# Kernel tuning notes

Hardware: AMD Instinct MI355X
Metric: run time of the kernel (lower is better)

Reference implementation:

```python
"""Hybrid bidirectional encoder trunk: DEPTH layers, each with parallel head groups (Hymba style).

Per layer (sandwich RMSNorm around every sub-layer, post-norm output added to the residual):
  x += 0.5 * post( SwiGLU_1( pre(x) ) )                      # macaron half-step FFN
  x +=       post( W_out [ A | B | C ]( pre(x) @ W_in ) )      # parallel token mixers
  x += 0.5 * post( SwiGLU_2( pre(x) ) )                      # macaron half-step FFN
  A: windowed GQA (+-128 tokens), learned per-head sink logit, shared T5 relative bias, banded blocks
  B: bidirectional HGRN2 (state expansion, lower-bounded forget gates, chunkwise), gated RMSNorm output
  C: global GQA with per-head QK-RMSNorm and 2-D axial rotary over the (t // GRID_W, t % GRID_W) grid,
     swept in 128-query blocks
Inputs: x (BATCH, SEQ, D_MODEL) float32 plus per-layer stacked weights.  Output: (BATCH, SEQ, D_MODEL).
"""
import math
import jax, jax.numpy as jnp
from jax import lax
import numpy as np

D_MODEL = 2048
BATCH = 1
SEQ = 8192
DEPTH = 4

HEAD_DIM = 64
A_HEADS = 12
A_KV_HEADS = 4
WINDOW = 128
A_BLOCK = 128
B_HEADS = 4
B_DK = 128
B_DV = 128
B_CHUNK = 16
C_HEADS = 12
C_KV_HEADS = 4
C_BLOCK = 128
ROPE_THETA = 10000.0
GRID_W = 64
REL_BUCKETS = 32
REL_MAX_DIST = 128
D_FF = 5632
EPS = 1e-6
NEG = -1e30

A_Q = A_HEADS * HEAD_DIM
A_KV = A_KV_HEADS * HEAD_DIM
B_W = B_HEADS * B_DK
B_VW = B_HEADS * B_DV
C_Q = C_HEADS * HEAD_DIM
C_KV = C_KV_HEADS * HEAD_DIM
IN_SPLITS = [A_Q, A_KV, A_KV, B_W, B_W, B_W, B_VW, B_VW, C_Q, C_KV, C_KV]
D_IN = sum(IN_SPLITS)
D_MIX = A_Q + B_VW + C_Q


def rms_norm(x, w):
    xf = x.astype(jnp.float32)
    y = xf * lax.rsqrt(jnp.mean(xf * xf, axis=-1, keepdims=True) + EPS)
    return (y * w.astype(jnp.float32)).astype(x.dtype)


def swiglu(x, wg, wu, wd):
    return (jax.nn.silu(x @ wg) * (x @ wu)) @ wd


def t5_bucket(rel):
    """Bidirectional T5 bucket of rel = key_pos - query_pos (int32)."""
    nb = REL_BUCKETS // 2
    max_exact = nb // 2
    n = jnp.abs(rel)
    nf = jnp.maximum(n, 1).astype(jnp.float32)
    large = max_exact + (jnp.log(nf / max_exact) / math.log(REL_MAX_DIST / max_exact)
                         * (nb - max_exact)).astype(jnp.int32)
    large = jnp.minimum(large, nb - 1)
    return jnp.where(rel > 0, nb, 0) + jnp.where(n < max_exact, n, large)


def axial_rope_tables(L):
    rows = L // GRID_W
    half = HEAD_DIM // 2
    inv = 1.0 / (ROPE_THETA ** (jnp.arange(0, half, 2, dtype=jnp.float32) / half))
    nf = inv.shape[0]
    row_ang = jnp.arange(rows, dtype=jnp.float32)[:, None] * inv
    col_ang = jnp.arange(GRID_W, dtype=jnp.float32)[:, None] * inv
    ang = jnp.concatenate([jnp.broadcast_to(row_ang[:, None, :], (rows, GRID_W, nf)),
                           jnp.broadcast_to(col_ang[None, :, :], (rows, GRID_W, nf))], axis=-1)
    ang = ang.reshape(L, 2 * nf)
    return jnp.cos(ang), jnp.sin(ang)


def apply_rope(x, cos, sin):
    xf = x.astype(jnp.float32).reshape(*x.shape[:-1], HEAD_DIM // 2, 2)
    x0, x1 = xf[..., 0], xf[..., 1]
    c = cos[None, :, None, :]
    s = sin[None, :, None, :]
    out = jnp.stack([x0 * c - x1 * s, x0 * s + x1 * c], axis=-1).reshape(x.shape)
    return out.astype(x.dtype)


def band_windows(t):
    B_, L = t.shape[0], t.shape[1]
    nb = L // A_BLOCK
    tp = jnp.pad(t, ((0, 0), (A_BLOCK, A_BLOCK), (0, 0), (0, 0)))
    tp = tp.reshape(B_, nb + 2, A_BLOCK, *t.shape[2:])
    return jnp.concatenate([tp[:, :-2], tp[:, 1:-1], tp[:, 2:]], axis=2)


def windowed_attention(q, k, v, sink, bias, valid):
    B_, L, _ = q.shape
    nb = L // A_BLOCK
    G = A_HEADS // A_KV_HEADS
    qb = q.reshape(B_, nb, A_BLOCK, A_KV_HEADS, G, HEAD_DIM)
    kw = band_windows(k.reshape(B_, L, A_KV_HEADS, HEAD_DIM))
    vw = band_windows(v.reshape(B_, L, A_KV_HEADS, HEAD_DIM))
    s = jnp.einsum('bnqkgd,bnskd->bnkgqs', qb, kw,
                   preferred_element_type=jnp.float32) * (HEAD_DIM ** -0.5)
    s = jnp.where(valid[None, :, None, None], s + bias, NEG)
    sink_col = jnp.broadcast_to(sink.astype(jnp.float32).reshape(A_KV_HEADS, G, 1, 1),
                                s.shape[:-1] + (1,))
    p = jax.nn.softmax(jnp.concatenate([s, sink_col], axis=-1), axis=-1)[..., :-1]
    o = jnp.einsum('bnkgqs,bnskd->bnqkgd', p.astype(v.dtype), vw)
    return o.reshape(B_, L, A_Q)


def chunked_linear_recurrence(q, k, v, log_f):
    """S_t = diag(f_t) S_{t-1} + k_t v_t^T ; o_t = S_t^T q_t, chunkwise.
    q,k,log_f: [B,L,H,DK]; v: [B,L,H,DV] -> o: [B,L,H,DV] float32."""
    B_, L, H, _ = q.shape
    n = L // B_CHUNK

    def chunks(a):
        return a.astype(jnp.float32).reshape(B_, n, B_CHUNK, H, a.shape[-1]).transpose(1, 0, 3, 2, 4)

    qc, kc, vc, gc = chunks(q), chunks(k), chunks(v), chunks(log_f)
    b = jnp.cumsum(gc, axis=-2)
    tri = jnp.tril(jnp.ones((B_CHUNK, B_CHUNK), dtype=bool))
    diff = jnp.where(tri[:, :, None], b[..., :, None, :] - b[..., None, :, :], -jnp.inf)
    att = jnp.einsum('nbhtc,nbhsc,nbhtsc->nbhts', qc, kc, jnp.exp(diff))
    intra = jnp.einsum('nbhts,nbhsv->nbhtv', att, vc)
    b_last = b[..., -1, :]
    chunk_kv = jnp.einsum('nbhsc,nbhsv->nbhcv', kc * jnp.exp(b_last[..., None, :] - b), vc)

    def step(S, inp):
        decay, kv = inp
        return decay[..., None] * S + kv, S

    S0 = jnp.zeros((B_, H, q.shape[-1], v.shape[-1]), jnp.float32)
    _, S_prev = lax.scan(step, S0, (jnp.exp(b_last), chunk_kv))
    inter = jnp.einsum('nbhtc,nbhcv->nbhtv', qc * jnp.exp(b), S_prev)
    return (intra + inter).transpose(1, 0, 3, 2, 4).reshape(B_, L, H, v.shape[-1])


def hgrn2_bidir(q_raw, zf, zb, i_raw, g_raw, lb, gnorm_w):
    B_, L, _ = q_raw.shape
    q = jax.nn.silu(q_raw).reshape(B_, L, B_HEADS, B_DK)
    v = i_raw.reshape(B_, L, B_HEADS, B_DV)

    def gates(z, lbd):
        z = z.astype(jnp.float32)
        lbd = lbd.astype(jnp.float32)
        log_f = jnp.logaddexp(jnp.log(lbd), jnp.log1p(-lbd) + jax.nn.log_sigmoid(z))
        kk = (1.0 - lbd) * jax.nn.sigmoid(-z)
        return (kk.reshape(B_, L, B_HEADS, B_DK), log_f.reshape(B_, L, B_HEADS, B_DK))

    kf, gf = gates(zf, lb[0])
    kb, gb = gates(zb, lb[1])
    o_fwd = chunked_linear_recurrence(q, kf, v, gf)
    flip = lambda a: jnp.flip(a, axis=1)
    o_bwd = flip(chunked_linear_recurrence(flip(q), flip(kb), flip(v), flip(gb)))
    o = rms_norm(o_fwd + o_bwd, gnorm_w) * jax.nn.silu(
        g_raw.astype(jnp.float32).reshape(B_, L, B_HEADS, B_DV))
    return o.reshape(B_, L, B_VW).astype(q_raw.dtype)


def axial_attention(q, k, v, qk_w, cos, sin):
    B_, L, _ = q.shape
    nb = L // C_BLOCK
    G = C_HEADS // C_KV_HEADS
    q = apply_rope(rms_norm(q.reshape(B_, L, C_HEADS, HEAD_DIM), qk_w[0]), cos, sin)
    k = apply_rope(rms_norm(k.reshape(B_, L, C_KV_HEADS, HEAD_DIM), qk_w[1]), cos, sin)
    v = v.reshape(B_, L, C_KV_HEADS, HEAD_DIM)
    qb = q.reshape(B_, nb, C_BLOCK, C_KV_HEADS, G, HEAD_DIM).transpose(1, 0, 2, 3, 4, 5)

    def block(qblk):
        s = jnp.einsum('bqkgd,bskd->bkgqs', qblk, k,
                       preferred_element_type=jnp.float32) * (HEAD_DIM ** -0.5)
        p = jax.nn.softmax(s, axis=-1)
        return jnp.einsum('bkgqs,bskd->bqkgd', p.astype(v.dtype), v)

    o = lax.map(block, qb)
    return o.transpose(1, 0, 2, 3, 4, 5).reshape(B_, L, C_Q)


def token_mix(h, w_in, w_out, sink, qk_w, lb, gnorm_w, bias, valid, cos, sin):
    proj = h @ w_in
    cuts = [int(c) for c in np.cumsum(IN_SPLITS)[:-1]]
    aq, ak, av, bq, bzf, bzb, bi, bg, cq, ck, cv = jnp.split(proj, cuts, axis=-1)
    ya = windowed_attention(aq, ak, av, sink, bias, valid)
    yb = hgrn2_bidir(bq, bzf, bzb, bi, bg, lb, gnorm_w)
    yc = axial_attention(cq, ck, cv, qk_w, cos, sin)
    return jnp.concatenate([ya, yb, yc], axis=-1) @ w_out


def setup_inputs(seed: int = 0) -> dict:
    key = jax.random.key(seed)
    ks = jax.random.split(key, 16)
    f32 = jnp.float32

    def nrm(k, shape, scale):
        return jax.random.normal(k, shape, f32) * scale

    return {
        "x": nrm(ks[0], (BATCH, SEQ, D_MODEL), 1.0),
        "w_in": nrm(ks[1], (DEPTH, D_MODEL, D_IN), D_MODEL ** -0.5),
        "w_out": nrm(ks[2], (DEPTH, D_MIX, D_MODEL), D_MIX ** -0.5),
        "ffn1_gate": nrm(ks[3], (DEPTH, D_MODEL, D_FF), D_MODEL ** -0.5),
        "ffn1_up": nrm(ks[4], (DEPTH, D_MODEL, D_FF), D_MODEL ** -0.5),
        "ffn1_down": nrm(ks[5], (DEPTH, D_FF, D_MODEL), D_FF ** -0.5),
        "ffn2_gate": nrm(ks[6], (DEPTH, D_MODEL, D_FF), D_MODEL ** -0.5),
        "ffn2_up": nrm(ks[7], (DEPTH, D_MODEL, D_FF), D_MODEL ** -0.5),
        "ffn2_down": nrm(ks[8], (DEPTH, D_FF, D_MODEL), D_FF ** -0.5),
        "norm_w": 1.0 + nrm(ks[9], (DEPTH, 6, D_MODEL), 0.02),
        "sink_logits": nrm(ks[10], (DEPTH, A_HEADS), 0.5),
        "qk_norm_w": 1.0 + nrm(ks[11], (DEPTH, 2, HEAD_DIM), 0.02),
        "hgrn_lb": nrm(ks[12], (DEPTH, 2, B_W), 0.1),
        "hgrn_norm_w": 1.0 + nrm(ks[13], (DEPTH, B_DV), 0.02),
        "rel_bias": nrm(ks[14], (REL_BUCKETS, A_HEADS), 0.1),
    }


def reference(x, w_in, w_out, ffn1_gate, ffn1_up, ffn1_down, ffn2_gate, ffn2_up, ffn2_down,
              norm_w, sink_logits, qk_norm_w, hgrn_lb, hgrn_norm_w, rel_bias):
    B_, L, _ = x.shape
    nb = L // A_BLOCK
    G = A_HEADS // A_KV_HEADS
    qi = jnp.arange(A_BLOCK)[:, None]
    sj = jnp.arange(3 * A_BLOCK)[None, :]
    rel = sj - A_BLOCK - qi
    band = jnp.abs(rel) <= WINDOW
    key_abs = (jnp.arange(nb)[:, None] - 1) * A_BLOCK + jnp.arange(3 * A_BLOCK)[None, :]
    in_range = (key_abs >= 0) & (key_abs < L)
    valid = band[None] & in_range[:, None, :]
    bias = rel_bias.astype(jnp.float32)[t5_bucket(rel)]
    bias = bias.transpose(2, 0, 1).reshape(A_KV_HEADS, G, A_BLOCK, 3 * A_BLOCK)
    cos, sin = axial_rope_tables(L)
    lb_c = jnp.cumsum(jax.nn.softmax(hgrn_lb.astype(jnp.float32), axis=0), axis=0)
    lbs = lb_c - lb_c[0:1]
    for l in range(DEPTH):
        h = rms_norm(x, norm_w[l, 0])
        x = x + 0.5 * rms_norm(swiglu(h, ffn1_gate[l], ffn1_up[l], ffn1_down[l]), norm_w[l, 1])
        h = rms_norm(x, norm_w[l, 2])
        y = token_mix(h, w_in[l], w_out[l], sink_logits[l], qk_norm_w[l], lbs[l],
                      hgrn_norm_w[l], bias, valid, cos, sin)
        x = x + rms_norm(y, norm_w[l, 3])
        h = rms_norm(x, norm_w[l, 4])
        x = x + 0.5 * rms_norm(swiglu(h, ffn2_gate[l], ffn2_up[l], ffn2_down[l]), norm_w[l, 5])
    return x
```

## Files before the change

### kernel.hip

```cpp
#include <hip/hip_runtime.h>
#include <hip/hip_bf16.h>
#include <cstdio>
#include <cstdint>
#include <cmath>
namespace pg8 {
#define PG8_LAS __attribute__((address_space(3)))
typedef unsigned short bf16_t;
typedef short bf16x8 __attribute__((ext_vector_type(8)));
typedef float f32x4 __attribute__((ext_vector_type(4)));
typedef unsigned u32x4 __attribute__((ext_vector_type(4)));
constexpr int BM = 256, BK = 64, HALF = 128, HTB = HALF * BK * 2  , STAGE_BYTES = 8 * HTB, NXCD = 8, WGM = 8;

__host__ __device__ __forceinline__ int lds_byte(int r, int c) { const int st = (r >> 4) * 2 + (c >> 5), rr = r & 15, cc = c & 31, ob = rr * 64 + cc * 2; return st * 1024 + (ob ^ (((ob >> 9) & 1) << 5)); }
__host__ __device__ __forceinline__ void stage_rc(int b, int& R, int& C) { const int st = b / 1024, sb = b % 1024, swz = sb ^ (((sb >> 9) & 1) << 5); R = (st >> 1) * 16 + swz / 64; C = (st & 1) * 32 + (swz % 64) / 2; }
__host__ __device__ __forceinline__ int perm32(int rho) { const int n = rho >> 4, i = rho & 15; return 8 * (i >> 2) + 4 * n + (i & 3); }

struct Unit { int pm, pn; };
struct Gemm { const bf16_t* A; const bf16_t* Bt; int M, N, K; };

struct StaticOrder {
    int nM, nN, nwg, G, c;
    __host__ __device__ void init(int M, int N, int G_, int c_) { nM = M / BM; nN = N / BM; nwg = nM * nN; G = G_; c = c_; }
    __host__ __device__ bool next(int i, Unit& u) const {
        const long L = (long)i * G + c; if (L >= nwg) return false;
        int wgid = (int)L; { const int q = nwg / NXCD, r = nwg % NXCD, xcd = wgid % NXCD, off = wgid / NXCD; wgid = (xcd < r ? xcd * (q + 1) : r * (q + 1) + (xcd - r) * q) + off; }
        const int nig = WGM * nN, gid = wgid / nig, fm = gid * WGM, gsz = (nM - fm) < WGM ? (nM - fm) : WGM;
        u.pm = fm + ((wgid % nig) % gsz); u.pn = (wgid % nig) / gsz; return true;
    }
    __device__ __forceinline__ void a_ready(const Unit&) const {}
    __device__ __forceinline__ void done(const Unit&) const {}
};

__device__ __forceinline__ unsigned cvt_pk_bf16(float lo, float hi) { unsigned r; asm volatile("v_cvt_pk_bf16_f32 %0, %1, %2" : "=v"(r) : "v"(lo), "v"(hi)); return r; }
typedef float f32x2 __attribute__((ext_vector_type(2)));
constexpr float LOG2E = 1.4426950408889634f;
constexpr float QSCALE = 0.125f * 1.4426950408889634f;
__device__ __forceinline__ float sigmoid_f(float x) { return __builtin_amdgcn_rcpf(1.0f + __builtin_amdgcn_exp2f(-LOG2E * x)); }

struct EpiF32 {
    static constexpr bool PERM = false, AFTER_DRAIN = false;
    float* C; int ldc;
    __device__ __forceinline__ void operator()(const f32x4 (&acc)[2][2][4][2], const Unit& u, int wr, int wc, int fr, int fq) const {
        const int row0 = u.pm * BM + wr * 64 + fr, col0 = u.pn * BM + wc * 32 + 4 * fq;
#pragma unroll
        for (int ai = 0; ai < 2; ++ai)
#pragma unroll
            for (int m = 0; m < 4; ++m) { float* rowp = C + (size_t)(row0 + ai * HALF + m * 16) * ldc + col0;
#pragma unroll
                for (int bj = 0; bj < 2; ++bj)
#pragma unroll
                    for (int n = 0; n < 2; ++n) *(f32x4*)(rowp + bj * HALF + n * 16) = acc[ai][bj][m][n]; }
    }
};

struct EpiSwiGLU {
    static constexpr bool PERM = true, AFTER_DRAIN = false;
    bf16_t* O; int ldc;
    __device__ __forceinline__ void operator()(const f32x4 (&acc)[2][2][4][2], const Unit& u, int wr, int wc, int fr, int fq) const {
        const int row0 = u.pm * BM + wr * 64 + fr, col0 = u.pn * HALF + wc * 32 + 8 * fq;
#pragma unroll
        for (int ai = 0; ai < 2; ++ai)
#pragma unroll
            for (int m = 0; m < 4; ++m) { bf16_t* rowp = O + (size_t)(row0 + ai * HALF + m * 16) * ldc + col0;
                float o[8];
#pragma unroll
                for (int n = 0; n < 2; ++n)
#pragma unroll
                    for (int i = 0; i < 4; ++i) { const float g = acc[ai][0][m][n][i], up = acc[ai][1][m][n][i]; o[4 * n + i] = g * sigmoid_f(g) * up; }
                u32x4 w; w.x = cvt_pk_bf16(o[0], o[1]); w.y = cvt_pk_bf16(o[2], o[3]); w.z = cvt_pk_bf16(o[4], o[5]); w.w = cvt_pk_bf16(o[6], o[7]);
                *(u32x4*)rowp = w; }
    }
};

struct EpiWin {
    static constexpr bool PERM = true, AFTER_DRAIN = false;
    bf16_t *AQ, *AK, *AV, *CQ, *CK, *CV;
    float *BQ, *KF, *FF, *KB, *FB, *BI, *SG;
    const float* lb;
    const float* qkw;
    const float* rtab; const float* ctab;
    __device__ __forceinline__ void operator()(const f32x4 (&acc)[2][2][4][2], const Unit& u, int wr, int wc, int fr, int fq) const {
        const int pn = u.pn, row0 = u.pm * BM + wr * 64 + fr, cl = wc * 32 + 8 * fq;
        if (pn < 5 || pn == 19) {
            bf16_t* base; int ldc, colt; float sc = 1.f;
            if (pn < 3) { base = AQ; ldc = 768; colt = pn * 256; sc = QSCALE; } else if (pn == 3) { base = AK; ldc = 256; colt = 0; } else if (pn == 4) { base = AV; ldc = 256; colt = 0; } else { base = CV; ldc = 256; colt = 0; }
#pragma unroll
            for (int ai = 0; ai < 2; ++ai)
#pragma unroll
                for (int m = 0; m < 4; ++m) { bf16_t* rowp = base + (size_t)(row0 + ai * HALF + m * 16) * ldc + colt + cl;
#pragma unroll
                    for (int bj = 0; bj < 2; ++bj) { const f32x4 v0 = acc[ai][bj][m][0] * sc, v1 = acc[ai][bj][m][1] * sc;
                        u32x4 w; w.x = cvt_pk_bf16(v0[0], v0[1]); w.y = cvt_pk_bf16(v0[2], v0[3]); w.z = cvt_pk_bf16(v1[0], v1[1]); w.w = cvt_pk_bf16(v1[2], v1[3]);
                        *(u32x4*)(rowp + bj * HALF) = w; } }
        } else if (pn < 15) {
            const int sec = (pn - 5) >> 1, colt = ((pn - 5) & 1) * 256;
            float* o1 = sec == 0 ? BQ : sec == 1 ? KF : sec == 2 ? KB : sec == 3 ? BI : SG;
            float* o2 = sec == 1 ? FF : FB;
            const float* lbp = lb + (sec == 2 ? 512 : 0);
#pragma unroll
            for (int bj = 0; bj < 2; ++bj) {
                const int col = colt + bj * HALF + cl;
                f32x4 lv0 = (f32x4){0.f, 0.f, 0.f, 0.f}, lv1 = lv0;
                if (sec == 1 || sec == 2) { lv0 = *(const f32x4*)(lbp + col); lv1 = *(const f32x4*)(lbp + col + 4); }
#pragma unroll
                for (int ai = 0; ai < 2; ++ai)
#pragma unroll
                    for (int m = 0; m < 4; ++m) { const size_t off = (size_t)(row0 + ai * HALF + m * 16) * 512 + col;
                        const f32x4 a0 = acc[ai][bj][m][0], a1 = acc[ai][bj][m][1];
                        if (sec == 0 || sec == 4) { f32x4 r0, r1;
#pragma unroll
                            for (int i = 0; i < 4; ++i) { r0[i] = a0[i] * sigmoid_f(a0[i]); r1[i] = a1[i] * sigmoid_f(a1[i]); }
                            *(f32x4*)(o1 + off) = r0; *(f32x4*)(o1 + off + 4) = r1;
                        } else if (sec == 3) { *(f32x4*)(o1 + off) = a0; *(f32x4*)(o1 + off + 4) = a1;
                        } else { f32x4 k0, k1, f0, f1;
#pragma unroll
                            for (int i = 0; i < 4; ++i) { const float s0 = sigmoid_f(a0[i]), s1 = sigmoid_f(a1[i]), n0 = sigmoid_f(-a0[i]), n1 = sigmoid_f(-a1[i]);
                                f0[i] = lv0[i] + (1.f - lv0[i]) * s0; f1[i] = lv1[i] + (1.f - lv1[i]) * s1; k0[i] = (1.f - lv0[i]) * n0; k1[i] = (1.f - lv1[i]) * n1; }
                            *(f32x4*)(o1 + off) = k0; *(f32x4*)(o1 + off + 4) = k1; *(f32x4*)(o2 + off) = f0; *(f32x4*)(o2 + off + 4) = f1; } }
            }
        } else {
            const bool isq = pn < 18; bf16_t* base = isq ? CQ : CK; const int ldc = isq ? 768 : 256, head = (isq ? (pn - 15) * 4 : 0) + wc;
            const float* w = qkw + (isq ? 0 : 64); const float sc = isq ? QSCALE : 1.f;
            f32x4 wv[2][2];
#pragma unroll
            for (int bj = 0; bj < 2; ++bj)
#pragma unroll
                for (int n = 0; n < 2; ++n) wv[bj][n] = *(const f32x4*)(w + 32 * bj + 8 * fq + 4 * n) * sc;
#pragma unroll
            for (int ai = 0; ai < 2; ++ai)
#pragma unroll
                for (int m = 0; m < 4; ++m) { const int row = row0 + ai * HALF + m * 16;
                    float ss = 0.f;
#pragma unroll
                    for (int bj = 0; bj < 2; ++bj)
#pragma unroll
                        for (int n = 0; n < 2; ++n) { const f32x4 x = acc[ai][bj][m][n]; ss += (x[0] * x[0] + x[1] * x[1]) + (x[2] * x[2] + x[3] * x[3]); }
                    ss += __shfl_xor(ss, 16); ss += __shfl_xor(ss, 32);
                    const float r = 1.0f / sqrtf(ss * (1.0f / 64.0f) + 1e-6f);
                    bf16_t* rowp = base + (size_t)row * ldc + head * 64 + 8 * fq;
#pragma unroll
                    for (int bj = 0; bj < 2; ++bj) { const float* tab = bj == 0 ? rtab + (size_t)(row >> 6) * 32 : ctab + (size_t)(row & 63) * 32;
                        float o[8];
#pragma unroll
                        for (int n = 0; n < 2; ++n) { const f32x4 x = acc[ai][bj][m][n] * r * wv[bj][n]; const f32x4 cs = *(const f32x4*)(tab + (4 * fq + 2 * n) * 2);
                            o[4 * n + 0] = x[0] * cs[0] - x[1] * cs[1]; o[4 * n + 1] = x[0] * cs[1] + x[1] * cs[0];
                            o[4 * n + 2] = x[2] * cs[2] - x[3] * cs[3]; o[4 * n + 3] = x[2] * cs[3] + x[3] * cs[2]; }
                        u32x4 wd; wd.x = cvt_pk_bf16(o[0], o[1]); wd.y = cvt_pk_bf16(o[2], o[3]); wd.z = cvt_pk_bf16(o[4], o[5]); wd.w = cvt_pk_bf16(o[6], o[7]);
                        *(u32x4*)(rowp + 32 * bj) = wd; } }
        }
    }
};
template <class Epi, class Sched, bool ALIGN_EPI = false, bool SP2 = false>
__device__ __forceinline__ void gemm_phase(PG8_LAS unsigned char* lds, const Gemm g, const Sched& S, const Epi& E) {
    int tid_l = threadIdx.x; asm volatile("" : "+v"(tid_l)); const int tid = tid_l, wid = __builtin_amdgcn_readfirstlane(tid >> 6), lane = tid & 63, wr = wid >> 2, wc = wid & 3, fr = lane & 15, fq = lane >> 4;
    const int K = g.K, nt = K / BK;
    unsigned voffA[2], voffB[2];
#pragma unroll
    for (int i = 0; i < 2; ++i) { int R, C; stage_rc(tid * 16 + i * 8192, R, C); const int Rb = Epi::PERM ? ((R & ~31) + perm32(R & 31)) : R;
        voffA[i] = (unsigned)(R * K + C) * 2u; voffB[i] = (unsigned)(Rb * K + C) * 2u; }
    const size_t kstep = (size_t)(BK * 2);
    const size_t hstep = (size_t)HALF * K * 2;
    const size_t tstep = 2 * hstep;
    const unsigned ldsw = (unsigned)wid * 1024u;
    const int aoff = lds_byte(wr * 64 + fr, fq * 8), boff = lds_byte(wc * 32 + fr, fq * 8);
#define PG8_SA(b, h) (((b) * 2 + (h)) * HTB)
#define PG8_SB(b, h) ((4 + (b) * 2 + (h)) * HTB)
#define PG8_STAGE(bufoff, gbase, voff) do { _Pragma("unroll") for (int _i = 0; _i < 2; ++_i) \
        __builtin_amdgcn_global_load_lds((const unsigned*)((const char*)(gbase) + (voff)[_i]), (PG8_LAS unsigned*)(lds + (bufoff) + ldsw + _i * 8192), 16, 0, 0); } while (0)
#define PG8_LDA(dst, b, h) do { _Pragma("unroll") for (int m = 0; m < 4; ++m) _Pragma("unroll") for (int k = 0; k < 2; ++k) dst[m][k] = *(const PG8_LAS bf16x8*)(lds + PG8_SA(b, h) + aoff + m * 2048 + k * 1024); } while (0)
#define PG8_LDB(dst, b, h) do { _Pragma("unroll") for (int n = 0; n < 2; ++n) _Pragma("unroll") for (int k = 0; k < 2; ++k) dst[n][k] = *(const PG8_LAS bf16x8*)(lds + PG8_SB(b, h) + boff + n * 2048 + k * 1024); } while (0)
#define PG8_MMA(ai, bj, At, Bt) do { __builtin_amdgcn_s_setprio(1); _Pragma("unroll") for (int m = 0; m < 4; ++m) _Pragma("unroll") for (int n = 0; n < 2; ++n) _Pragma("unroll") for (int k = 0; k < 2; ++k) \
        acc[ai][bj][m][n] = __builtin_amdgcn_mfma_f32_16x16x32_bf16(Bt[n][k], At[m][k], acc[ai][bj][m][n], 0, 0, 0); __builtin_amdgcn_s_setprio(0); } while (0)
#define PG8_WAIT_V(n) asm volatile("s_waitcnt vmcnt(" #n ")" ::: "memory")
#define PG8_WAIT_L(n) asm volatile("s_waitcnt lgkmcnt(" #n ")" ::: "memory")
#define PG8_BAR __builtin_amdgcn_s_barrier()
#define PG8_SCHED __builtin_amdgcn_sched_barrier(0)
    Unit cur, nxt; int ui = 0;
    if (!S.next(0, cur)) return;
    f32x4 acc[2][2][4][2];
#pragma unroll
    for (int a = 0; a < 2; ++a)
#pragma unroll
        for (int b = 0; b < 2; ++b)
#pragma unroll
            for (int m = 0; m < 4; ++m)
#pragma unroll
                for (int n = 0; n < 2; ++n) acc[a][b][m][n] = (f32x4){0.f, 0.f, 0.f, 0.f};
    bf16x8 At[4][2], B0[2][2], B1[2][2];
    const char* cA = (const char*)g.A + (size_t)cur.pm * tstep; const char* cB = (const char*)g.Bt + (size_t)cur.pn * tstep;
    S.a_ready(cur);
    if constexpr (SP2) {
        PG8_STAGE(PG8_SB(0, 0), cB, voffB); PG8_STAGE(PG8_SB(0, 1), cB + hstep, voffB); PG8_STAGE(PG8_SA(0, 0), cA, voffA); PG8_STAGE(PG8_SA(0, 1), cA + hstep, voffA);
        if (wr == 1) PG8_BAR;
        PG8_WAIT_V(2); PG8_BAR;
        PG8_STAGE(PG8_SB(1, 0), cB + kstep, voffB); PG8_STAGE(PG8_SA(1, 0), cA + kstep, voffA); PG8_STAGE(PG8_SB(1, 1), cB + hstep + kstep, voffB);
        PG8_WAIT_V(6); PG8_BAR;
    } else {
        PG8_STAGE(PG8_SB(0, 0), cB, voffB); PG8_STAGE(PG8_SA(0, 0), cA, voffA); PG8_STAGE(PG8_SB(0, 1), cB + hstep, voffB); PG8_STAGE(PG8_SA(0, 1), cA + hstep, voffA);
        if (wr == 1) PG8_BAR;
        PG8_WAIT_V(4); PG8_BAR;
        PG8_STAGE(PG8_SB(1, 0), cB + kstep, voffB); PG8_STAGE(PG8_SA(1, 0), cA + kstep, voffA); PG8_STAGE(PG8_SB(1, 1), cB + hstep + kstep, voffB);
        PG8_WAIT_V(6); PG8_BAR;
    }
    for (;;) {
        const bool has_next = S.next(ui + 1, nxt);
        const char* nA = has_next ? (const char*)g.A + (size_t)nxt.pm * tstep : cA; const char* nB = has_next ? (const char*)g.Bt + (size_t)nxt.pn * tstep : cB;
        for (int t = 0; t < nt; t += 2) {
            const bool last = (t == nt - 2);
            const char* a1 = cA + (size_t)(t + 1) * kstep;
            const char* a2 = last ? nA : cA + (size_t)(t + 2) * kstep; const char* b2 = last ? nB : cB + (size_t)(t + 2) * kstep;
            const char* a3 = a2 + kstep; const char* b3 = b2 + kstep;
            if (last && has_next) S.a_ready(nxt);
            if constexpr (SP2) {
            PG8_LDB(B0, 0, 0); PG8_LDB(B1, 0, 1); PG8_SCHED; PG8_LDA(At, 0, 0); PG8_STAGE(PG8_SA(1, 1), a1 + hstep, voffA);
            PG8_WAIT_V(8); PG8_WAIT_L(0); PG8_BAR; PG8_MMA(0, 0, At, B0); PG8_MMA(0, 1, At, B1); PG8_BAR; PG8_SCHED;
            PG8_LDA(At, 0, 1); PG8_STAGE(PG8_SB(0, 0), b2, voffB); PG8_STAGE(PG8_SB(0, 1), b2 + hstep, voffB); PG8_STAGE(PG8_SA(0, 0), a2, voffA);
            PG8_WAIT_V(8); PG8_WAIT_L(0); PG8_BAR; PG8_MMA(1, 0, At, B0); PG8_MMA(1, 1, At, B1); PG8_BAR; PG8_SCHED;
            PG8_LDB(B0, 1, 0); PG8_LDB(B1, 1, 1); PG8_SCHED; PG8_LDA(At, 1, 0); PG8_STAGE(PG8_SA(0, 1), a2 + hstep, voffA);
            PG8_WAIT_V(8); PG8_WAIT_L(0); PG8_BAR; PG8_MMA(0, 0, At, B0); PG8_MMA(0, 1, At, B1); PG8_BAR; PG8_SCHED;
            PG8_LDA(At, 1, 1); PG8_STAGE(PG8_SB(1, 0), b3, voffB); PG8_STAGE(PG8_SB(1, 1), b3 + hstep, voffB); PG8_STAGE(PG8_SA(1, 0), a3, voffA);
            PG8_WAIT_V(8); PG8_WAIT_L(0); PG8_BAR; PG8_MMA(1, 0, At, B0); PG8_MMA(1, 1, At, B1); PG8_BAR; PG8_SCHED;
            } else {
            PG8_LDB(B0, 0, 0); PG8_SCHED; PG8_LDA(At, 0, 0); PG8_STAGE(PG8_SA(1, 1), a1 + hstep, voffA);
            PG8_WAIT_L(8); PG8_BAR; PG8_WAIT_L(0); PG8_MMA(0, 0, At, B0); PG8_BAR; PG8_SCHED;
            PG8_LDB(B1, 0, 1); PG8_STAGE(PG8_SB(0, 0), b2, voffB);
            PG8_BAR; PG8_WAIT_L(0); PG8_MMA(0, 1, At, B1); PG8_BAR;
            PG8_LDA(At, 0, 1); PG8_STAGE(PG8_SA(0, 0), a2, voffA);
            PG8_BAR; PG8_WAIT_L(0); PG8_MMA(1, 0, At, B0); PG8_BAR; PG8_SCHED;
            PG8_STAGE(PG8_SB(0, 1), b2 + hstep, voffB);
            PG8_WAIT_V(6); PG8_BAR; PG8_MMA(1, 1, At, B1); PG8_BAR;
            PG8_LDB(B0, 1, 0); PG8_SCHED; PG8_LDA(At, 1, 0); PG8_STAGE(PG8_SA(0, 1), a2 + hstep, voffA);
            PG8_WAIT_L(8); PG8_BAR; PG8_WAIT_L(0); PG8_MMA(0, 0, At, B0); PG8_BAR; PG8_SCHED;
            PG8_LDB(B1, 1, 1); PG8_STAGE(PG8_SB(1, 0), b3, voffB);
            PG8_BAR; PG8_WAIT_L(0); PG8_MMA(0, 1, At, B1); PG8_BAR;
            PG8_LDA(At, 1, 1); PG8_STAGE(PG8_SA(1, 0), a3, voffA);
            PG8_BAR; PG8_WAIT_L(0); PG8_MMA(1, 0, At, B0); PG8_BAR; PG8_SCHED;
            PG8_STAGE(PG8_SB(1, 1), b3 + hstep, voffB);
            PG8_WAIT_V(6); PG8_BAR; PG8_MMA(1, 1, At, B1); PG8_BAR;
            }
        }
        if constexpr (ALIGN_EPI) { if (wr == 0) PG8_BAR; }
        if constexpr (!Epi::AFTER_DRAIN) { E(acc, cur, wr, wc, fr, fq); S.done(cur); }
        if (!has_next) break;
#pragma unroll
        for (int a = 0; a < 2; ++a)
#pragma unroll
            for (int b = 0; b < 2; ++b)
#pragma unroll
                for (int m = 0; m < 4; ++m)
#pragma unroll
                    for (int n = 0; n < 2; ++n) acc[a][b][m][n] = (f32x4){0.f, 0.f, 0.f, 0.f};
        cur = nxt; cA = nA; cB = nB; ++ui;
        if constexpr (ALIGN_EPI) { if (wr == 1) PG8_BAR; }
    }
    PG8_WAIT_V(0);
    if constexpr (!ALIGN_EPI) { if (wr == 0) PG8_BAR; }
    PG8_BAR;
    if constexpr (Epi::AFTER_DRAIN) { E.fused(acc, cur, wr, wc, fr, fq, lds, wid, lane); S.done(cur); }
#undef PG8_SA
#undef PG8_SB
#undef PG8_STAGE
#undef PG8_LDA
#undef PG8_LDB
#undef PG8_MMA
#undef PG8_WAIT_V
#undef PG8_WAIT_L
#undef PG8_BAR
#undef PG8_SCHED
}
}

#include <hip/hip_bf16.h>
#include <cmath>
namespace attn_body {
using bf16=__hip_bfloat16;
using bf16x8=__attribute__((ext_vector_type(8)))short;
using s16x4=__attribute__((ext_vector_type(4)))short;
using f32x16=__attribute__((ext_vector_type(16)))float;
using u32x4=__attribute__((ext_vector_type(4)))unsigned;
constexpr int SEQ=8192,D=64;
constexpr int NW=8,QBLK=32,QB=QBLK*NW,KVBLK=64;
constexpr int ATTN_UNIT_ROWS=QB;
__device__ __forceinline__ int crow(int r,int hi){return (r&3)+8*(r>>2)+4*hi;}
#define SBAR() __builtin_amdgcn_sched_barrier(0)
__device__ __forceinline__ void cmask(f32x16&p0,f32x16&p1,int jb,int qrel,int hi){
  const float NEG=-INFINITY; int kb=64*jb+4*hi;
  #pragma unroll
  for(int r=0;r<16;++r){int kv=kb+(r&3)+8*(r>>2); if(kv>qrel)p0[r]=NEG; if(kv+32>qrel)p1[r]=NEG;}
}

constexpr int NSLOT=3, SLOTB=8192;
constexpr int LDS_K=0, LDS_V=NSLOT*SLOTB, LDS_WS=2*NSLOT*SLOTB, LDS_OST=LDS_WS+NW*64*4, LDS_BYTES=LDS_OST+NW*4096;
constexpr int LDS_TB=LDS_BYTES;
template<int MODE> __device__ __forceinline__ void wmask(f32x16&p0,f32x16&p1,int kb,int qabs,int hi,const __attribute__((address_space(3))) float*tbl){
  if constexpr(MODE==1){ const int base=kb+4*hi-qabs+128;
    #pragma unroll
    for(int r=0;r<16;++r){ const int i0=base+(r&3)+8*(r>>2),i1=i0+32; const bool v0=(unsigned)i0<=256u,v1=(unsigned)i1<=256u;
      const float b0=tbl[v0?i0:0],b1=tbl[v1?i1:0]; p0[r]=v0?p0[r]+b0:-INFINITY; p1[r]=v1?p1[r]+b1:-INFINITY; } }
}
constexpr float C2=0.125f*1.4426950408889634f;
__device__ __forceinline__ void glds16(const void*gsrc,unsigned lds_dst){unsigned keep;
  asm volatile("s_mov_b32 %0, m0\n\ts_mov_b32 m0, %2\n\ts_nop 0\n\tglobal_load_lds_dwordx4 %1, off\n\ts_mov_b32 m0, %0":"=&s"(keep):"v"(gsrc),"s"(lds_dst):"memory");}
__device__ __forceinline__ float max3f(float a,float b,float c){float r;asm("v_max3_f32 %0, %1, %2, %3":"=v"(r):"v"(a),"v"(b),"v"(c));return r;}
__device__ __forceinline__ float max2f(float a,float b){float r;asm("v_max_f32_e32 %0, %1, %2":"=v"(r):"v"(a),"v"(b));return r;}
__device__ __forceinline__ float fadd_s(float a,float b){float r;asm("v_add_f32_e32 %0, %1, %2":"=v"(r):"v"(a),"v"(b));return r;}
__device__ __forceinline__ float fsub_s(float a,float b){float r;asm("v_sub_f32_e32 %0, %1, %2":"=v"(r):"v"(a),"v"(b));return r;}
typedef float f32x2_t __attribute__((ext_vector_type(2))); typedef __bf16 bf16x2_t __attribute__((ext_vector_type(2)));
__device__ __forceinline__ unsigned cvtpk_s(float lo,float hi){f32x2_t v={lo,hi};bf16x2_t b=__builtin_convertvector(v,bf16x2_t);return __builtin_bit_cast(unsigned,b);}
#define WAIT_BAR(N) asm volatile("s_waitcnt vmcnt(" #N ") lgkmcnt(0)\n\ts_barrier":::"memory")

__device__ __forceinline__ void qkt(f32x16&p0,f32x16&p1,const char*Kslot,const bf16x8*qr,const f32x16&negm,int r32,int hi){
  const char*kb=Kslot+hi*1024+r32*16;
  #pragma unroll
  for(int d0=0;d0<4;++d0){
    const bf16x8 b0=*reinterpret_cast<const bf16x8*>(kb+d0*2048);
    const bf16x8 b1=*reinterpret_cast<const bf16x8*>(kb+d0*2048+512);
    if(d0==0){p0=__builtin_amdgcn_mfma_f32_32x32x16_bf16(b0,qr[0],negm,0,0,0);p1=__builtin_amdgcn_mfma_f32_32x32x16_bf16(b1,qr[0],negm,0,0,0);}
    else{p0=__builtin_amdgcn_mfma_f32_32x32x16_bf16(b0,qr[d0],p0,0,0,0);p1=__builtin_amdgcn_mfma_f32_32x32x16_bf16(b1,qr[d0],p1,0,0,0);}}
}
typedef __attribute__((address_space(3))) const char* lds_cptr;
typedef short v4i16_t __attribute__((ext_vector_type(4)));
__device__ __forceinline__ void kload8(bf16x8*kf,lds_cptr kp){
  kf[0]=*(const __attribute__((address_space(3))) bf16x8*)(kp);      kf[1]=*(const __attribute__((address_space(3))) bf16x8*)(kp+512);
  kf[2]=*(const __attribute__((address_space(3))) bf16x8*)(kp+2048); kf[3]=*(const __attribute__((address_space(3))) bf16x8*)(kp+2560);
  kf[4]=*(const __attribute__((address_space(3))) bf16x8*)(kp+4096); kf[5]=*(const __attribute__((address_space(3))) bf16x8*)(kp+4608);
  kf[6]=*(const __attribute__((address_space(3))) bf16x8*)(kp+6144); kf[7]=*(const __attribute__((address_space(3))) bf16x8*)(kp+6656);
}
__device__ __forceinline__ void kload2(bf16x8*kf,lds_cptr kp,int j){ kf[2*j]=*(const __attribute__((address_space(3))) bf16x8*)(kp+j*2048); kf[2*j+1]=*(const __attribute__((address_space(3))) bf16x8*)(kp+j*2048+512); }
__device__ __forceinline__ s16x4 vtr(lds_cptr p){ return __builtin_bit_cast(s16x4,__builtin_amdgcn_ds_read_tr16_b64_v4i16((__attribute__((address_space(3))) v4i16_t*)p)); }
__device__ __forceinline__ float rowmax(const f32x16&p0,const f32x16&p1){
  float a=max3f(p0[0],p0[1],p1[0]),b=max3f(p0[2],p0[3],p1[1]);a=max3f(a,p1[2],p1[3]);
  #pragma unroll
  for(int r=4;r<16;r+=4){a=max3f(a,p0[r],p0[r+1]);b=max3f(b,p0[r+2],p0[r+3]);a=max3f(a,p1[r],p1[r+1]);b=max3f(b,p1[r+2],p1[r+3]);}
  const float m=max2f(a,b);
  auto rr=__builtin_amdgcn_permlane32_swap(__float_as_uint(m),__float_as_uint(m),false,false);
  return max2f(__uint_as_float(rr[0]),__uint_as_float(rr[1]));
}
__device__ __forceinline__ void pv(f32x16*o,int vb,bf16x8 pa0,bf16x8 pa1,bf16x8 pa2,bf16x8 pa3){
  #pragma unroll
  for(int d0=0;d0<2;++d0){s16x4 lo[4],hi[4];
    #pragma unroll
    for(int ks=0;ks<4;++ks){
      asm volatile("ds_read_b64_tr_b16 %0,%1 offset:%c2":"=&v"(lo[ks]):"v"(vb),"i"(d0*4096+ks*1024):"memory");
      asm volatile("ds_read_b64_tr_b16 %0,%1 offset:%c2":"=&v"(hi[ks]):"v"(vb),"i"(d0*4096+ks*1024+512):"memory");}
    asm volatile("s_waitcnt lgkmcnt(0)":::"memory");SBAR();
    #define PK(k) (bf16x8){lo[k][0],lo[k][1],lo[k][2],lo[k][3],hi[k][0],hi[k][1],hi[k][2],hi[k][3]}
    o[d0]=__builtin_amdgcn_mfma_f32_32x32x16_bf16(pa0,PK(0),o[d0],0,0,0);
    o[d0]=__builtin_amdgcn_mfma_f32_32x32x16_bf16(pa1,PK(1),o[d0],0,0,0);
    o[d0]=__builtin_amdgcn_mfma_f32_32x32x16_bf16(pa2,PK(2),o[d0],0,0,0);
    o[d0]=__builtin_amdgcn_mfma_f32_32x32x16_bf16(pa3,PK(3),o[d0],0,0,0);
    #undef PK
  }
}

#ifndef ATTN_STORE16
#define ATTN_STORE16(p,v) (*(u32x4*)(p)=(v))
#endif
template<int THRL,int QP,int KP,int OP,int MODE,bool PART=false> __device__ __forceinline__ void attn_unit(int q0,int NT,const bf16*Qh,const bf16*__restrict__ Kh,const bf16*__restrict__ Vh,bf16*Oh,char*shm,const float*tbg=nullptr,float sink2=0.f,int kb0=0,float*Po=nullptr,float*Pml=nullptr){
  int tid_l=threadIdx.x; asm volatile("":"+v"(tid_l)); const int tid=tid_l,lane=tid&63,r32=lane&31,hi=lane>>5; const int wid=__builtin_amdgcn_readfirstlane(tid>>6);
  __attribute__((address_space(3))) float* tblL=(__attribute__((address_space(3))) float*)((__attribute__((address_space(3))) char*)shm+LDS_TB);
  if constexpr(MODE==1){ if(tid<257)tblL[tid]=tbg[tid]; }

  const bf16*Qw=Qh+(long)(q0+wid*QBLK)*QP;

  const unsigned lds0=(unsigned)(uintptr_t)shm;
  float*wsf=(float*)(shm+LDS_WS)+wid*64;
  const bf16*ksrc=Kh+(long)lane*KP+wid*8;
  const bf16*vsrc=Vh+(long)(16*(wid&3)+(lane>>2))*KP+(wid>>2)*32+(lane&3)*8;
  const unsigned kdst=lds0+LDS_K+wid*1024, vdst=lds0+LDS_V+wid*1024;
  #define DMA_K(t,slot) glds16(ksrc+(long)(t)*KVBLK*KP,(unsigned)__builtin_amdgcn_readfirstlane(kdst+(slot)))
  #define DMA_V(t,slot) glds16(vsrc+(long)(t)*KVBLK*KP,(unsigned)__builtin_amdgcn_readfirstlane(vdst+(slot)))
  const int vb0=(int)(lds0+LDS_V)+((lane>>4)&1)*32+(lane&3)*8+(4*hi+((lane&15)>>2))*64;
  const char*Kbase=shm+LDS_K; bf16x8 kf[8];
  const lds_cptr shm3=(lds_cptr)shm; const lds_cptr kp0=shm3+LDS_K+hi*1024+r32*16; const lds_cptr vp0=shm3+LDS_V+((lane>>4)&1)*32+(lane&3)*8+(4*hi+((lane&15)>>2))*64;

  DMA_K(0,0);DMA_V(0,0);DMA_K(1,SLOTB);
  bf16x8 qr[4];
  #pragma unroll
  for(int d0=0;d0<4;++d0)qr[d0]=*reinterpret_cast<const bf16x8*>(&Qw[(long)r32*QP+d0*16+hi*8]);
  float mhat=0.f,l_reg=0.f;f32x16 o[2];o[0]=f32x16{};o[1]=f32x16{};f32x16 negm=f32x16{};asm volatile("":"+v"(negm));
  const int qrel=wid*QBLK+r32; const int qabs=q0+qrel;
  #define CMASK(P0,P1,t) wmask<MODE>(P0,P1,kb0+(t)*64,qabs,hi,tblL)
  bool resc=false;
  #define START(P0,P1) do{ float rm=rowmax(P0,P1); if constexpr(MODE==1) rm=__builtin_fmaxf(rm,sink2); resc=false; \
    { const float dl=rm; mhat=fadd_s(mhat,dl); \
      _Pragma("unroll") for(int r=0;r<16;++r){P0[r]=fsub_s(P0[r],dl);P1[r]=fsub_s(P1[r],dl);} \
      _Pragma("unroll") for(int r=0;r<16;++r)negm[r]=-mhat; asm volatile("":"+v"(negm)); } \
    _Pragma("unroll") for(int r=0;r<16;++r)P0[r]=__builtin_amdgcn_exp2f(P0[r]); }while(0)
  #define RESC() do{ if(resc){ asm volatile("s_waitcnt lgkmcnt(0)":::"memory"); \
      _Pragma("unroll") for(int d_=0;d_<2;++d_) _Pragma("unroll") for(int r=0;r<16;++r)o[d_][r]*=wsf[crow(r,hi)]; } }while(0)
  f32x16 pA0,pA1,pB0,pB1;
  int sl_prev=0,sl_cur=0,sl_next=SLOTB;
  #define ROT() do{sl_prev=sl_cur;sl_cur=sl_next;sl_next=(sl_next==(NSLOT-1)*SLOTB)?0:sl_next+SLOTB;}while(0)
  DMA_K(2,2*SLOTB);
  WAIT_BAR(3);
  qkt(pA0,pA1,Kbase,qr,negm,r32,hi);asm volatile("s_nop 15\n\ts_nop 7":"+v"(pA0),"+v"(pA1));CMASK(pA0,pA1,0);
  START(pA0,pA1);
  _Pragma("unroll") for(int r=0;r<16;++r)pA1[r]=__builtin_amdgcn_exp2f(pA1[r]);
  WAIT_BAR(0);
  DMA_K(3,0);DMA_V(1,SLOTB);
  ROT();
  kload8(kf,kp0+sl_cur);
  WAIT_BAR(2);
  s16x4 vlo[8],vhi[8]; u32x4 pw0,pw1,pw2,pw3;
  #define PKW(P,B) cvtpk_s(P[B],P[B+1])
  #define PAF(k) __builtin_bit_cast(bf16x8,pw##k)
  #define VFR(i) (bf16x8){vlo[i][0],vlo[i][1],vlo[i][2],vlo[i][3],vhi[i][0],vhi[i][1],vhi[i][2],vhi[i][3]}
  #define PIN(x) asm volatile("":"+v"(x))
  #define MX3(a,b,c) __builtin_fmaxf(__builtin_fmaxf((a),(b)),(c))
  #define GAPA(MF,A0,A1,A2,A3,W0,W1,PW) do{ MF; sacc+=A0; sacc+=A1; sacc+=A2; sacc+=A3; PIN(sacc); W0; W1; PIN(PW); SBAR(); }while(0)
  #define EX(v) __builtin_amdgcn_exp2f(v)
  #define GAPB(MF,X,B) do{ MF; X[B]=EX(X[B]); X[B+1]=EX(X[B+1]); X[B+2]=EX(X[B+2]); X[B+3]=EX(X[B+3]); PIN(X); SBAR(); }while(0)
  #define VRD(i) do{ vlo[i]=vtr(vp_+(((i)>>2)*4096+((i)&3)*1024)); vhi[i]=vtr(vp_+(((i)>>2)*4096+((i)&3)*1024+512)); }while(0)
  #define KRD(G,j) do{ if(G){ kload2(kf,kp0+sl_next,j); SBAR(); } }while(0)
  #define STEP(C0,C1,P0,P1,t,GK,GV,GL) do{ SBAR(); \
    const lds_cptr vp_=vp0+sl_prev; \
    VRD(0); SBAR(); float sacc=(P0[0]+P0[1]); \
    GAPA(C0=__builtin_amdgcn_mfma_f32_32x32x16_bf16(kf[0],qr[0],negm,0,0,0), P0[2],P0[3],P0[4],P0[5],     pw0[0]=PKW(P0,0), pw0[1]=PKW(P0,2), pw0); \
    VRD(4); SBAR(); GAPA(C1=__builtin_amdgcn_mfma_f32_32x32x16_bf16(kf[1],qr[0],negm,0,0,0), P0[6],P0[7],P0[8],P0[9],     pw0[2]=PKW(P0,4), pw0[3]=PKW(P0,6), pw0); \
    VRD(1); SBAR(); GAPA(C0=__builtin_amdgcn_mfma_f32_32x32x16_bf16(kf[2],qr[1],C0,0,0,0),   P0[10],P0[11],P0[12],P0[13], pw1[0]=PKW(P0,8), pw1[1]=PKW(P0,10), pw1); \
    VRD(5); SBAR(); GAPA(C1=__builtin_amdgcn_mfma_f32_32x32x16_bf16(kf[3],qr[1],C1,0,0,0),   P0[14],P0[15],P1[0],P1[1],   pw1[2]=PKW(P0,12),pw1[3]=PKW(P0,14), pw1); \
    VRD(2); SBAR(); GAPA(C0=__builtin_amdgcn_mfma_f32_32x32x16_bf16(kf[4],qr[2],C0,0,0,0),   P1[2],P1[3],P1[4],P1[5],     pw2[0]=PKW(P1,0), pw2[1]=PKW(P1,2), pw2); \
    VRD(6); SBAR(); GAPA(C1=__builtin_amdgcn_mfma_f32_32x32x16_bf16(kf[5],qr[2],C1,0,0,0),   P1[6],P1[7],P1[8],P1[9],     pw2[2]=PKW(P1,4), pw2[3]=PKW(P1,6), pw2); \
    VRD(3); SBAR(); GAPA(C0=__builtin_amdgcn_mfma_f32_32x32x16_bf16(kf[6],qr[3],C0,0,0,0),   P1[10],P1[11],P1[12],P1[13], pw3[0]=PKW(P1,8), pw3[1]=PKW(P1,10), pw3); \
    VRD(7); SBAR(); GAPA(C1=__builtin_amdgcn_mfma_f32_32x32x16_bf16(kf[7],qr[3],C1,0,0,0),   P1[14],P1[15],0.f,0.f,       pw3[2]=PKW(P1,12),pw3[3]=PKW(P1,14), pw3); \
    l_reg+=sacc; \
    if(GK){DMA_K((t)+3,sl_cur);} if(GV){DMA_V((t)+1,sl_next);} \
    CMASK(C0,C1,t); \
    { float a=MX3(C0[0],C0[1],C1[0]),b=MX3(C0[2],C0[3],C1[1]); a=MX3(a,C1[2],C1[3]); \
      _Pragma("unroll") for(int r=4;r<16;r+=4){a=MX3(a,C0[r],C0[r+1]);b=MX3(b,C0[r+2],C0[r+3]);a=MX3(a,C1[r],C1[r+1]);b=MX3(b,C1[r+2],C1[r+3]);} \
      float rm=__builtin_fmaxf(a,b); { auto rr=__builtin_amdgcn_permlane32_swap(__float_as_uint(rm),__float_as_uint(rm),false,false); rm=__builtin_fmaxf(__uint_as_float(rr[0]),__uint_as_float(rr[1])); } \
      resc=false; \
      if(__builtin_expect(__any(rm>(float)THRL),0)){ const float dl=__builtin_fmaxf(rm,0.f); mhat+=dl; \
        _Pragma("unroll") for(int r=0;r<16;++r){C0[r]-=dl;C1[r]-=dl;} \
        _Pragma("unroll") for(int r=0;r<16;++r)negm[r]=-mhat; asm volatile("":"+v"(negm)); \
        const float f=__builtin_amdgcn_exp2f(-dl); l_reg*=f; if(hi==0)wsf[r32]=f; resc=true; } } \
    SBAR(); \
    GAPB(o[0]=__builtin_amdgcn_mfma_f32_32x32x16_bf16(PAF(0),VFR(0),o[0],0,0,0), C0,0); \
    GAPB(o[1]=__builtin_amdgcn_mfma_f32_32x32x16_bf16(PAF(0),VFR(4),o[1],0,0,0), C0,4); \
    KRD(GL,0); GAPB(o[0]=__builtin_amdgcn_mfma_f32_32x32x16_bf16(PAF(1),VFR(1),o[0],0,0,0), C0,8); \
    KRD(GL,1); GAPB(o[1]=__builtin_amdgcn_mfma_f32_32x32x16_bf16(PAF(1),VFR(5),o[1],0,0,0), C0,12); \
    KRD(GL,2); GAPB(o[0]=__builtin_amdgcn_mfma_f32_32x32x16_bf16(PAF(2),VFR(2),o[0],0,0,0), C1,0); \
    KRD(GL,3); GAPB(o[1]=__builtin_amdgcn_mfma_f32_32x32x16_bf16(PAF(2),VFR(6),o[1],0,0,0), C1,4); \
    GAPB(o[0]=__builtin_amdgcn_mfma_f32_32x32x16_bf16(PAF(3),VFR(3),o[0],0,0,0), C1,8); \
    GAPB(o[1]=__builtin_amdgcn_mfma_f32_32x32x16_bf16(PAF(3),VFR(7),o[1],0,0,0), C1,12); \
    }while(0)
  int t=1;
  #undef CMASK
  #define CMASK(P0,P1,t) wmask<MODE>(P0,P1,kb0+(t)*64,qabs,hi,tblL)
  for(;t+5<NT;t+=2){
    STEP(pB0,pB1,pA0,pA1,t,true,true,true);     WAIT_BAR(2); RESC(); ROT();
    STEP(pA0,pA1,pB0,pB1,t+1,true,true,true);   WAIT_BAR(2); RESC(); ROT();
  }
  #undef CMASK
  #define CMASK(P0,P1,t) wmask<MODE>(P0,P1,kb0+(t)*64,qabs,hi,tblL)
  #define ENDW(tt) do{ if((tt)+3<NT){WAIT_BAR(2);} else if((tt)+2<NT){WAIT_BAR(1);} else {WAIT_BAR(0);} }while(0)
  for(;t+1<NT;t+=2){
    STEP(pB0,pB1,pA0,pA1,t,(t+3<NT),(t+1<NT),(t+1<NT));       ENDW(t);   RESC(); ROT();
    STEP(pA0,pA1,pB0,pB1,t+1,(t+4<NT),(t+2<NT),(t+2<NT));     ENDW(t+1); RESC(); ROT();
  }
  STEP(pB0,pB1,pA0,pA1,NT-1,false,false,false); RESC();
  { float sacc=pB0[0]+pB0[1]; _Pragma("unroll") for(int r=2;r<16;++r)sacc+=pB0[r]; _Pragma("unroll") for(int r=0;r<16;++r)sacc+=pB1[r]; l_reg+=sacc;
    pw0=(u32x4){PKW(pB0,0),PKW(pB0,2),PKW(pB0,4),PKW(pB0,6)};pw1=(u32x4){PKW(pB0,8),PKW(pB0,10),PKW(pB0,12),PKW(pB0,14)};pw2=(u32x4){PKW(pB1,0),PKW(pB1,2),PKW(pB1,4),PKW(pB1,6)};pw3=(u32x4){PKW(pB1,8),PKW(pB1,10),PKW(pB1,12),PKW(pB1,14)};
    SBAR(); pv(o,vb0+sl_cur,PAF(0),PAF(1),PAF(2),PAF(3)); }
  #undef PKW
  #undef PAF
  #undef VFR
  #undef PIN
  #undef MX3
  #undef GAPA
  #undef GAPB
  #undef EX
  #undef VRD
  #undef KRD
  #undef STEP
  #undef ENDW
  {auto rr=__builtin_amdgcn_permlane32_swap(__float_as_uint(l_reg),__float_as_uint(l_reg),false,false);l_reg=__uint_as_float(rr[0])+__uint_as_float(rr[1]);}
  if constexpr(MODE==1) l_reg+=__builtin_amdgcn_exp2f(sink2-mhat);
  if constexpr(PART){
    if(hi==0){ Pml[(wid*QBLK+r32)*2]=mhat; Pml[(wid*QBLK+r32)*2+1]=l_reg; }
    float*Pw=Po+(long)(wid*QBLK)*64+r32;
    #pragma unroll
    for(int r=0;r<16;++r){ Pw[crow(r,hi)*64]=o[0][r]; Pw[crow(r,hi)*64+32]=o[1][r]; }
  } else {
  if(hi==0)wsf[32+r32]=l_reg;asm volatile("s_waitcnt lgkmcnt(0)":::"memory");
  float rli[16];
  #pragma unroll
  for(int r=0;r<16;++r)rli[r]=__builtin_amdgcn_rcpf(wsf[32+crow(r,hi)]);
  bf16*Ow=Oh+(long)(q0+wid*QBLK)*OP;
  { bf16*stg=(bf16*)(shm+LDS_OST)+wid*2048;
    #pragma unroll
    for(int r=0;r<16;++r){const int orow=crow(r,hi);
      #pragma unroll
      for(int d0=0;d0<2;++d0)stg[orow*64+d0*32+r32]=__float2bfloat16(o[d0][r]*rli[r]);}
    asm volatile("s_waitcnt lgkmcnt(0)":::"memory");
    #pragma unroll
    for(int i=0;i<4;++i){const int row=i*8+(lane>>3),ch=lane&7; const u32x4 v=*(const u32x4*)(stg+row*64+ch*8); ATTN_STORE16(Ow+(long)row*OP+ch*8,v);} }
  }
  asm volatile("s_waitcnt lgkmcnt(0)\n\ts_barrier":::"memory");
  #undef DMA_K
  #undef DMA_V
  #undef CMASK
  #undef START
  #undef RESC
  #undef ROT
}
constexpr int ATTN_LDS_BYTES=LDS_BYTES+1056;
#undef SBAR
#undef WAIT_BAR
}

namespace hg {
typedef short s16x4 __attribute__((ext_vector_type(4)));
typedef short s16x8 __attribute__((ext_vector_type(8)));
typedef float f32x4 __attribute__((ext_vector_type(4)));
typedef unsigned u32x4 __attribute__((ext_vector_type(4)));
typedef unsigned u32x2 __attribute__((ext_vector_type(2)));
#define HG_LAS __attribute__((address_space(3)))
constexpr int T = 8192, SEG = 128, NSEG = 64, HW = 512;
constexpr int PV = 272;
typedef float f32x2_t __attribute__((ext_vector_type(2))); typedef __bf16 bf16x2_t __attribute__((ext_vector_type(2)));
__device__ __forceinline__ unsigned pk(float lo, float hi) { f32x2_t v = {lo, hi}; bf16x2_t b = __builtin_convertvector(v, bf16x2_t); return __builtin_bit_cast(unsigned, b); }
#define HG_DPP_ADD(v, ctrl) v += __builtin_bit_cast(float, __builtin_amdgcn_update_dpp(0, __builtin_bit_cast(int, v), ctrl, 0xF, 0xF, true))
__device__ __forceinline__ float row16_sum(float v) { HG_DPP_ADD(v, 0xB1); HG_DPP_ADD(v, 0x4E); HG_DPP_ADD(v, 0x124); HG_DPP_ADD(v, 0x128); return v; }

__device__ __forceinline__ void pass1(int G, int bid, const float* FF, const float* KF, const float* FB, const float* KB, const float* BI, float* P, float* Dg, HG_LAS unsigned char* lds) {
    int tid_l = threadIdx.x; asm volatile("" : "+v"(tid_l));
    const int tid = tid_l, lane = tid & 63, w = __builtin_amdgcn_readfirstlane(tid >> 6), l16 = lane & 15, g = lane >> 4, c = tid & 127, qt = tid >> 7;
    constexpr int VT = 0, KT = 128 * PV, TQ = 3 * 128 * PV;
    for (int u = bid; u < 4 * NSEG; u += G) {
        const int h = u >> 6, seg = u & 63, tok0 = seg * SEG;
        const size_t ub = (size_t)tok0 * HW + h * 128; const int lo = 32 * qt * HW + c;
        {
            const float* vb = BI + ub;
#pragma unroll
            for (int jj = 0; jj < 4; ++jj) { float x[8];
#pragma unroll
                for (int j = 0; j < 8; ++j) x[j] = (vb + (8 * jj + j) * HW)[lo];
                u32x4 o; o.x = pk(x[0], x[1]); o.y = pk(x[2], x[3]); o.z = pk(x[4], x[5]); o.w = pk(x[6], x[7]);
                *(HG_LAS u32x4*)(lds + VT + c * PV + (32 * qt + 8 * jj) * 2) = o; }
        }
        float kw0[32], kw1[32];
        {
            float f[32];
#pragma unroll
            for (int j = 0; j < 32; ++j) { f[j] = (FF + ub + j * HW)[lo]; kw0[j] = (KF + ub + j * HW)[lo]; }
            float run = 1.f;
#pragma unroll
            for (int j = 31; j >= 0; --j) { kw0[j] *= run; run *= f[j]; }
            *(HG_LAS float*)(lds + TQ + (0 * 4 + qt) * 512 + c * 4) = run;
        }
        {
            float f[32];
#pragma unroll
            for (int j = 0; j < 32; ++j) { f[j] = (FB + ub + j * HW)[lo]; kw1[j] = (KB + ub + j * HW)[lo]; }
            float run = 1.f;
#pragma unroll
            for (int j = 0; j < 32; ++j) { kw1[j] *= run; run *= f[j]; }
            *(HG_LAS float*)(lds + TQ + (1 * 4 + qt) * 512 + c * 4) = run;
        }
        __syncthreads();
        {
            float t0[4], t1[4];
#pragma unroll
            for (int q = 0; q < 4; ++q) { t0[q] = *(HG_LAS float*)(lds + TQ + (0 * 4 + q) * 512 + c * 4); t1[q] = *(HG_LAS float*)(lds + TQ + (1 * 4 + q) * 512 + c * 4); }
            float x0 = 1.f, x1 = 1.f;
#pragma unroll
            for (int q = 0; q < 4; ++q) { if (q > qt) x0 *= t0[q]; if (q < qt) x1 *= t1[q]; }
            if (qt == 0) { Dg[((size_t)(h * 2 + 0) * NSEG + seg) * 128 + c] = (t0[0] * t0[1]) * (t0[2] * t0[3]); Dg[((size_t)(h * 2 + 1) * NSEG + seg) * 128 + c] = (t1[0] * t1[1]) * (t1[2] * t1[3]); }
#pragma unroll
            for (int jj = 0; jj < 4; ++jj) { u32x4 o0, o1;
                o0.x = pk(kw0[8 * jj + 0] * x0, kw0[8 * jj + 1] * x0); o0.y = pk(kw0[8 * jj + 2] * x0, kw0[8 * jj + 3] * x0); o0.z = pk(kw0[8 * jj + 4] * x0, kw0[8 * jj + 5] * x0); o0.w = pk(kw0[8 * jj + 6] * x0, kw0[8 * jj + 7] * x0);
                o1.x = pk(kw1[8 * jj + 0] * x1, kw1[8 * jj + 1] * x1); o1.y = pk(kw1[8 * jj + 2] * x1, kw1[8 * jj + 3] * x1); o1.z = pk(kw1[8 * jj + 4] * x1, kw1[8 * jj + 5] * x1); o1.w = pk(kw1[8 * jj + 6] * x1, kw1[8 * jj + 7] * x1);
                *(HG_LAS u32x4*)(lds + KT + c * PV + (32 * qt + 8 * jj) * 2) = o0;
                *(HG_LAS u32x4*)(lds + KT + 128 * PV + c * PV + (32 * qt + 8 * jj) * 2) = o1; }
        }
        __syncthreads();
        {
            s16x8 bfr[4];
#pragma unroll
            for (int kk = 0; kk < 4; ++kk) bfr[kk] = *(const HG_LAS s16x8*)(lds + VT + (16 * w + l16) * PV + (32 * kk + 8 * g) * 2);
#pragma unroll
            for (int dir = 0; dir < 2; ++dir) {
                float* Pp = P + ((size_t)(h * 2 + dir) * NSEG + seg) * 16384 + 16 * w; const int plo = 4 * g * 128 + l16;
#pragma unroll
                for (int i = 0; i < 8; ++i) { f32x4 acc = (f32x4){0.f, 0.f, 0.f, 0.f};
#pragma unroll
                    for (int kk = 0; kk < 4; ++kk) { const s16x8 a = *(const HG_LAS s16x8*)(lds + KT + dir * 128 * PV + (16 * i + l16) * PV + (32 * kk + 8 * g) * 2);
                        acc = __builtin_amdgcn_mfma_f32_16x16x32_bf16(a, bfr[kk], acc, 0, 0, 0); }
#pragma unroll
                    for (int r = 0; r < 4; ++r) (Pp + (16 * i + r) * 128)[plo] = acc[r]; }
            }
        }
        __syncthreads();
    }
}

__device__ __forceinline__ void scan(int G, int vcu, const float* P, const float* Dg, float* SS) {
    int tid_l = threadIdx.x; asm volatile("" : "+v"(tid_l));
    for (int e = vcu * 512 + tid_l; e < 8 * 16384; e += G * 512) {
        const int hd = e >> 14, cv = e & 16383, c = cv >> 7, dir = hd & 1;
        float Sv = 0.f;
        for (int s0 = 0; s0 < NSEG; s0 += 8) { float p[8], d[8];
#pragma unroll
            for (int j = 0; j < 8; ++j) { const int sg = dir ? NSEG - 1 - (s0 + j) : s0 + j; p[j] = P[((size_t)hd * NSEG + sg) * 16384 + cv]; d[j] = Dg[((size_t)hd * NSEG + sg) * 128 + c]; }
#pragma unroll
            for (int j = 0; j < 8; ++j) { const int sg = dir ? NSEG - 1 - (s0 + j) : s0 + j; SS[((size_t)hd * NSEG + sg) * 16384 + cv] = Sv; Sv = d[j] * Sv + p[j]; } }
    }
}

__device__ __forceinline__ void pass2(int G, int bid, const float* BQ, const float* KF, const float* FF, const float* KB, const float* FB, const float* BI, const float* SGt, const float* SS,
                                      const float* gnw, unsigned short* MIX, HG_LAS unsigned char* lds) {
    int tid_l = threadIdx.x; asm volatile("" : "+v"(tid_l));
    const int tid = tid_l, lane = tid & 63, w = __builtin_amdgcn_readfirstlane(tid >> 6), l16 = lane & 15, g = lane >> 4, c = tid & 127, ch_t = tid >> 7;
    constexpr int VT = 0, QT = 128 * PV, KT = QT + 64 * PV, KPT = KT + 64 * PV, KPP = 144, DCH = KPT + 128 * KPP, NRM = DCH + 2048, RSTD = NRM + 4096;
    for (int u = bid; u < 4 * NSEG; u += G) {
        const int h = u >> 6, seg = u & 63, tok0 = seg * SEG;
        {
            const float* vb = BI + (size_t)tok0 * HW + h * 128; const int lo = 32 * ch_t * HW + c;
#pragma unroll
            for (int jj = 0; jj < 4; ++jj) { float x[8];
#pragma unroll
                for (int j = 0; j < 8; ++j) x[j] = (vb + (8 * jj + j) * HW)[lo];
                u32x4 o; o.x = pk(x[0], x[1]); o.y = pk(x[2], x[3]); o.z = pk(x[4], x[5]); o.w = pk(x[6], x[7]);
                *(HG_LAS u32x4*)(lds + VT + c * PV + (32 * ch_t + 8 * jj) * 2) = o; }
        }
        f32x4 O[8];
#pragma unroll
        for (int i = 0; i < 8; ++i) O[i] = (f32x4){0.f, 0.f, 0.f, 0.f};
#pragma unroll
        for (int dir = 0; dir < 2; ++dir) {
            const float* Fp = dir ? FB : FF; const float* Kp = dir ? KB : KF;
            f32x4 St[8];
            { const float* sp = SS + ((size_t)(h * 2 + dir) * NSEG + seg) * 16384 + 16 * w; const int lo = 4 * g * 128 + l16;
              asm volatile("" ::: "memory");
#pragma unroll
              for (int i = 0; i < 8; ++i)
#pragma unroll
                  for (int r = 0; r < 4; ++r) St[i][r] = (sp + (16 * i + r) * 128)[lo]; }
#pragma unroll
            for (int hq = 0; hq < 2; ++hq) {
                const int hh = dir ? 1 - hq : hq;
                {
                    const size_t ub = (size_t)(tok0 + 64 * hh) * HW + h * 128; const int lo = 16 * ch_t * HW + c;
                    float f[16], k[16], q[16];
                    asm volatile("" ::: "memory");
#pragma unroll
                    for (int j = 0; j < 16; ++j) { f[j] = (Fp + ub + j * HW)[lo]; k[j] = (Kp + ub + j * HW)[lo]; q[j] = (BQ + ub + j * HW)[lo]; }
                    float kp[16]; float cum = 1.f, run = 1.f;
                    if (dir == 0) {
#pragma unroll
                        for (int j = 0; j < 16; ++j) { cum *= f[j]; q[j] *= cum; const float kk = k[j]; k[j] = kk * __builtin_amdgcn_rcpf(fmaxf(cum, 1e-30f)); kp[j] = kk; }
#pragma unroll
                        for (int j = 15; j >= 0; --j) { kp[j] *= run; run *= f[j]; }
                    } else {
#pragma unroll
                        for (int j = 15; j >= 0; --j) { cum *= f[j]; q[j] *= cum; const float kk = k[j]; k[j] = kk * __builtin_amdgcn_rcpf(fmaxf(cum, 1e-30f)); kp[j] = kk; }
#pragma unroll
                        for (int j = 0; j < 16; ++j) { kp[j] *= run; run *= f[j]; }
                    }
#pragma unroll
                    for (int j = 0; j < 16; ++j) { *(HG_LAS unsigned short*)(lds + QT + (16 * ch_t + j) * PV + c * 2) = (unsigned short)(pk(q[j], 0.f) & 0xffffu);
                                                   *(HG_LAS unsigned short*)(lds + KT + (16 * ch_t + j) * PV + c * 2) = (unsigned short)(pk(k[j], 0.f) & 0xffffu); }
                    u32x4 o0, o1; o0.x = pk(kp[0], kp[1]); o0.y = pk(kp[2], kp[3]); o0.z = pk(kp[4], kp[5]); o0.w = pk(kp[6], kp[7]); o1.x = pk(kp[8], kp[9]); o1.y = pk(kp[10], kp[11]); o1.z = pk(kp[12], kp[13]); o1.w = pk(kp[14], kp[15]);
                    *(HG_LAS u32x4*)(lds + KPT + c * KPP + (16 * ch_t) * 2) = o0; *(HG_LAS u32x4*)(lds + KPT + c * KPP + (16 * ch_t) * 2 + 16) = o1;
                    *(HG_LAS float*)(lds + DCH + ch_t * 512 + c * 4) = cum;
                }
                __syncthreads();
#pragma unroll
                for (int cq = 0; cq < 4; ++cq) {
                    const int ch = dir ? 3 - cq : cq, tr = 16 * ch, cg = 4 * hh + ch;
                    f32x4 at = (f32x4){0.f, 0.f, 0.f, 0.f};
#pragma unroll
                    for (int m = 0; m < 4; ++m) { const s16x8 a = *(const HG_LAS s16x8*)(lds + KT + (tr + l16) * PV + (32 * m + 8 * g) * 2); const s16x8 b = *(const HG_LAS s16x8*)(lds + QT + (tr + l16) * PV + (32 * m + 8 * g) * 2);
                        at = __builtin_amdgcn_mfma_f32_16x16x32_bf16(a, b, at, 0, 0, 0); }
#pragma unroll
                    for (int r = 0; r < 4; ++r) { const int s = 4 * g + r; const bool keep = dir ? (s >= l16) : (s <= l16); at[r] = keep ? at[r] : 0.f; }
                    u32x4 pa4; pa4.x = pk(at[0], at[1]); pa4.y = pk(at[2], at[3]); pa4.z = 0u; pa4.w = 0u; const s16x8 pa = __builtin_bit_cast(s16x8, pa4);
                    const u32x2 bv2 = *(const HG_LAS u32x2*)(lds + VT + (16 * w + l16) * PV + (64 * hh + tr + 4 * g) * 2);
                    u32x4 bv4; bv4.x = bv2.x; bv4.y = bv2.y; bv4.z = 0u; bv4.w = 0u; const s16x8 bv = __builtin_bit_cast(s16x8, bv4);
                    f32x4 o = O[cg];
                    o = __builtin_amdgcn_mfma_f32_16x16x32_bf16(pa, bv, o, 0, 0, 0);
#pragma unroll
                    for (int m = 0; m < 4; ++m) { u32x4 sb; sb.x = pk(St[2 * m][0], St[2 * m][1]); sb.y = pk(St[2 * m][2], St[2 * m][3]); sb.z = pk(St[2 * m + 1][0], St[2 * m + 1][1]); sb.w = pk(St[2 * m + 1][2], St[2 * m + 1][3]);
                        const u32x2 qa = *(const HG_LAS u32x2*)(lds + QT + (tr + l16) * PV + (32 * m + 4 * g) * 2), qb = *(const HG_LAS u32x2*)(lds + QT + (tr + l16) * PV + (32 * m + 16 + 4 * g) * 2);
                        u32x4 qq; qq.x = qa.x; qq.y = qa.y; qq.z = qb.x; qq.w = qb.y;
                        o = __builtin_amdgcn_mfma_f32_16x16x32_bf16(__builtin_bit_cast(s16x8, qq), __builtin_bit_cast(s16x8, sb), o, 0, 0, 0); }
                    O[cg] = o;
#pragma unroll
                    for (int i = 0; i < 8; ++i) { const f32x4 dv = *(const HG_LAS f32x4*)(lds + DCH + ch * 512 + (16 * i + 4 * g) * 4);
                        const u32x2 a2 = *(const HG_LAS u32x2*)(lds + KPT + (16 * i + l16) * KPP + (tr + 4 * g) * 2);
                        u32x4 a4; a4.x = a2.x; a4.y = a2.y; a4.z = 0u; a4.w = 0u;
                        St[i] = __builtin_amdgcn_mfma_f32_16x16x32_bf16(__builtin_bit_cast(s16x8, a4), bv, St[i] * dv, 0, 0, 0); }
                }
                __syncthreads();
            }
        }
#pragma unroll
        for (int cg = 0; cg < 8; ++cg)
#pragma unroll
            for (int r = 0; r < 4; ++r) { const float s = row16_sum(O[cg][r] * O[cg][r]); if (l16 == 0) *(HG_LAS float*)(lds + NRM + w * 512 + (16 * cg + 4 * g + r) * 4) = s; }
        __syncthreads();
        if (tid < 128) { float s = 0.f;
#pragma unroll
            for (int ww = 0; ww < 8; ++ww) s += *(HG_LAS float*)(lds + NRM + ww * 512 + tid * 4);
            *(HG_LAS float*)(lds + RSTD + tid * 4) = 1.0f / sqrtf(s * (1.0f / 128.0f) + 1e-6f); }
        __syncthreads();
        {
            const float gw = gnw[16 * w + l16];
            const float* sgb = SGt + (size_t)tok0 * HW + h * 128 + 16 * w; const int slo = 4 * g * HW + l16;
            unsigned short* mb = MIX + (size_t)tok0 * 2048 + 768 + h * 128 + 16 * w; const int mlo = 4 * g * 2048 + l16;
            asm volatile("" ::: "memory");
#pragma unroll
            for (int cg = 0; cg < 8; ++cg) { const f32x4 rs = *(const HG_LAS f32x4*)(lds + RSTD + (16 * cg + 4 * g) * 4);
#pragma unroll
                for (int r = 0; r < 4; ++r) {
                    const float y = O[cg][r] * rs[r] * gw * (sgb + (16 * cg + r) * HW)[slo];
                    (mb + (16 * cg + r) * 2048)[mlo] = (unsigned short)(pk(y, 0.f) & 0xffffu); } }
        }
        __syncthreads();
    }
}
#undef HG_DPP_ADD
}

constexpr int NWAVES = 8;
#ifndef MK_SPLIT
#define MK_SPLIT 0
#endif
constexpr int S = 8192, DM = 2048, DFF = 5632, DIN = 5120, NL = 4;
constexpr int NGU = 2 * DFF;
constexpr float EPS = 1e-6f;
constexpr size_t MiB = 1u << 20;
constexpr size_t WS_CTL = 0, CTL_ZERO_BYTES = 1 * MiB;
constexpr size_t WS_TAB = 1 * MiB;
constexpr size_t TAB_RT = 0, TAB_CT = 16384, TAB_TB = 24576, TAB_LB = 40960;
constexpr size_t WS_W = 2 * MiB;
constexpr size_t W_GU1 = 0, W_DN1 = 44 * MiB, W_WIN = 66 * MiB, W_WOUT = 86 * MiB, W_GU2 = 94 * MiB, W_DN2 = 138 * MiB, W_LAYER = 160 * MiB;
constexpr size_t WS_X = WS_W + NL * W_LAYER;
constexpr size_t WS_Y = WS_X + 64 * MiB;
constexpr size_t WS_H = WS_Y + 64 * MiB;
constexpr size_t WS_ACT = WS_H + 32 * MiB;
constexpr size_t WS_MIX = WS_ACT + 88 * MiB;
constexpr size_t WS_AQ = WS_MIX + 32 * MiB, WS_AK = WS_AQ + 12 * MiB, WS_AV = WS_AK + 4 * MiB, WS_CQ = WS_AV + 4 * MiB, WS_CK = WS_CQ + 12 * MiB, WS_CV = WS_CK + 4 * MiB;
constexpr size_t WS_B = WS_CV + 4 * MiB;
constexpr size_t BSZ = 16 * MiB;
constexpr size_t WS_SS = WS_B + 9 * BSZ;
constexpr size_t WS_DG = WS_SS + 32 * MiB;
constexpr size_t WS_PO = WS_DG + 1 * MiB;
constexpr size_t WS_PML = WS_PO + 16 * MiB;
constexpr size_t WS_END = WS_PML + 1 * MiB;
constexpr int CW_BAR = 4096;
constexpr int RING_OFF = 0, RING_BYTES = 131072;
constexpr int LDSCTL_OFF = RING_BYTES, MISC_OFF = LDSCTL_OFF + 320;
constexpr int LDS_BYTES = 147456;

#define GAS __attribute__((address_space(1)))
#define LAS __attribute__((address_space(3)))
typedef unsigned short bf16;
typedef unsigned v4u __attribute__((ext_vector_type(4)));
typedef unsigned v2u __attribute__((ext_vector_type(2)));
typedef float f32x4 __attribute__((ext_vector_type(4)));
typedef GAS unsigned gu32;
#define RLX_AGENT __ATOMIC_RELAXED, __HIP_MEMORY_SCOPE_AGENT
#define LDS_WAIT() asm volatile("s_waitcnt lgkmcnt(0)" ::: "memory")
#define VM_WAIT() asm volatile("s_waitcnt vmcnt(0)" ::: "memory")
__device__ __forceinline__ unsigned f2bf(float f) { unsigned u = __builtin_bit_cast(unsigned, f); return (u + 0x7fffu + ((u >> 16) & 1u)) >> 16; }
__device__ __forceinline__ unsigned pk2(float lo, float hi) { return f2bf(lo) | (f2bf(hi) << 16); }
__device__ __forceinline__ float bf2f(bf16 b) { return __uint_as_float((unsigned)b << 16); }

#define XB_TMO      128
#define XB_XCNT(j)  (256  + 64 * (j))
#define XB_XSUB(j)  (1280 + 64 * (j))
#define XB_XGEN(j)  (2304 + 64 * (j))
#define XB_TOP      3328
#define XB_TOPGEN   3392
#define XCD_BAR_WORDS 3456
#define XB_SPIN_CAP (1u << 18)

__device__ __forceinline__ unsigned xb_ld(unsigned* p)              { return __hip_atomic_load(p, __ATOMIC_RELAXED, __HIP_MEMORY_SCOPE_AGENT); }
__device__ __forceinline__ unsigned xb_add(unsigned* p, unsigned v) { return __hip_atomic_fetch_add(p, v, __ATOMIC_RELAXED, __HIP_MEMORY_SCOPE_AGENT); }
__device__ __forceinline__ unsigned xb_xcc_id() { return (unsigned)__builtin_amdgcn_s_getreg((3 << 11) | 20) & 0xFu; }
#define XB_SPIN(cond, bar) do { unsigned _sp = 0; while (cond) { __builtin_amdgcn_s_sleep(1); \
    if ((++_sp & 255u) == 0u) { if (xb_ld(&(bar)[XB_TMO])) break; if (_sp > XB_SPIN_CAP) { atomicAdd(&(bar)[XB_TMO], 1u); break; } } } } while (0)

struct XcdBarrier {
    unsigned* bar; unsigned x;
    volatile LAS unsigned* st;
};

__device__ __forceinline__ XcdBarrier xcd_barrier_post(unsigned* bar, volatile LAS unsigned* st) {
    XcdBarrier b; b.bar = bar; b.x = xb_xcc_id(); b.st = st;
    if (threadIdx.x == 0) (void)xb_add(&bar[XB_XCNT(b.x)], 1u);
    return b;
}
__device__ __forceinline__ void xcd_barrier_complete(unsigned* bar, unsigned x, unsigned& nloc, unsigned& nx) {
    const unsigned G = gridDim.x * gridDim.y * gridDim.z;
    unsigned sum, cnt, mine, sp = 0u;
    for (;;) {
        sum = 0u; cnt = 0u; mine = 0u;
#pragma unroll
        for (unsigned j = 0; j < 16; ++j) { const unsigned c = xb_ld(&bar[XB_XCNT(j)]); sum += c; cnt += (c > 0u) ? 1u : 0u; mine = (j == x) ? c : mine; }
        if (sum == G) break;
        __builtin_amdgcn_s_sleep(1);
        if ((++sp & 255u) == 0u) { if (xb_ld(&bar[XB_TMO])) break; if (sp > XB_SPIN_CAP) { atomicAdd(&bar[XB_TMO], 1u); break; } }
    }
    nloc = mine > 0u ? mine : 1u; nx = cnt > 0u ? cnt : 1u;
}

__device__ __forceinline__ void xcd_barrier(const XcdBarrier& b) {
    asm volatile("s_waitcnt vmcnt(0)" ::: "memory");
    __syncthreads();
    if (threadIdx.x == 0) {
        unsigned* bar = b.bar;
        __builtin_amdgcn_s_waitcnt(0);
        unsigned nloc = b.st[0], nx = b.st[1];
        if (nloc == 0u) { xcd_barrier_complete(bar, b.x, nloc, nx); b.st[0] = nloc; b.st[1] = nx; }
        const unsigned old = xb_add(&bar[XB_XSUB(b.x)], 1u);
        const unsigned gen = old / nloc;
        if (old + 1u == (gen + 1u) * nloc) {
            __builtin_amdgcn_fence(__ATOMIC_RELEASE, "agent");
            asm volatile("s_waitcnt vmcnt(0)" ::: "memory");
            const unsigned og = xb_add(&bar[XB_TOP], 1u);
            const unsigned tg = og / nx;
            if (og + 1u == (tg + 1u) * nx) xb_add(&bar[XB_TOPGEN], 1u);
            else XB_SPIN(xb_ld(&bar[XB_TOPGEN]) == tg, bar);
            __builtin_amdgcn_fence(__ATOMIC_ACQUIRE, "agent");
            xb_add(&bar[XB_XGEN(b.x)], 1u);
            asm volatile("s_waitcnt vmcnt(0)" ::: "memory");
        } else {
            XB_SPIN(xb_ld(&bar[XB_XGEN(b.x)]) == gen, bar);
            __builtin_amdgcn_fence(__ATOMIC_ACQUIRE, "agent");
            asm volatile("s_waitcnt vmcnt(0)" ::: "memory");
        }
    }
    __syncthreads();
}


struct Frame {
    LAS unsigned char* lds;
    volatile LAS unsigned* MISC;
    gu32* ctl;
    int tid, lane, wave, vcu, G;
};
__device__ __forceinline__ float wave_sum(float v) {
#pragma unroll
    for (int o = 1; o < 64; o <<= 1) v += __shfl_xor(v, o);
    return v;
}
__device__ __forceinline__ float wave_max(float v) {
#pragma unroll
    for (int o = 1; o < 64; o <<= 1) v = fmaxf(v, __shfl_xor(v, o));
    return v;
}
#define DPP_ADD(v, ctrl) v += __builtin_bit_cast(float, __builtin_amdgcn_update_dpp(0, __builtin_bit_cast(int, v), ctrl, 0xF, 0xF, true))
__device__ __forceinline__ float wave_sum_fast(float v) {
    DPP_ADD(v, 0xB1); DPP_ADD(v, 0x4E); DPP_ADD(v, 0x124); DPP_ADD(v, 0x128);
    { auto rr = __builtin_amdgcn_permlane16_swap(__float_as_uint(v), __float_as_uint(v), false, false); v = __uint_as_float(rr[0]) + __uint_as_float(rr[1]); }
    { auto rr = __builtin_amdgcn_permlane32_swap(__float_as_uint(v), __float_as_uint(v), false, false); v = __uint_as_float(rr[0]) + __uint_as_float(rr[1]); }
    return v;
}

__device__ __forceinline__ void p0_transpose_item(const float* W, int K, int N, bf16* WT, int k0, int n0, int drow, LAS float* scr, int lane) {
#pragma unroll 8
    for (int i = 0; i < 32; ++i) { const int kk = 2 * i + (lane >> 5); scr[kk * 33 + (lane & 31)] = W[(size_t)(k0 + kk) * N + n0 + (lane & 31)]; }
    LDS_WAIT(); asm volatile("" ::: "memory");
    const int c = lane & 7;
#pragma unroll
    for (int j = 0; j < 4; ++j) { const int n = (lane >> 3) + 8 * j; const LAS float* s = scr + (8 * c) * 33 + n;
        v4u o; o.x = pk2(s[0 * 33], s[1 * 33]); o.y = pk2(s[2 * 33], s[3 * 33]); o.z = pk2(s[4 * 33], s[5 * 33]); o.w = pk2(s[6 * 33], s[7 * 33]);
        *(GAS v4u*)(WT + (size_t)(drow + n) * K + k0 + 8 * c) = o; }
    LDS_WAIT(); asm volatile("" ::: "memory");
}
__device__ __forceinline__ int t5_bucket(int rel) {
    const int n = rel < 0 ? -rel : rel;
    int b;
    if (n < 8) b = n; else { const int lg = 31 - __builtin_clz((unsigned)(n * n)); b = 8 + (lg - 6); if (b > 15) b = 15; }
    return (rel > 0 ? 16 : 0) + b;
}

struct Args { const float* in[15]; float* out; unsigned char* ws; int ph_lo, ph_hi; };

__device__ __forceinline__ void row_phase(const Frame& F, const float* X, const float* Y, float* Xout, bf16* Hout, const float* wpost, const float* wnext, float coef) {
    const int gw = F.vcu * NWAVES + F.wave, NGW = F.G * NWAVES;
    for (int r = gw; r < S; r += NGW) {
        const GAS f32x4* yr = (const GAS f32x4*)(Y + (size_t)r * DM) + F.lane; const GAS f32x4* xr = (const GAS f32x4*)(X + (size_t)r * DM) + F.lane;
        f32x4 y[8], x[8]; float s = 0.f;
#pragma unroll
        for (int j = 0; j < 8; ++j) { y[j] = yr[64 * j]; x[j] = xr[64 * j]; s += (y[j].x * y[j].x + y[j].y * y[j].y) + (y[j].z * y[j].z + y[j].w * y[j].w); }
        const float r1 = coef / sqrtf(wave_sum(s) * (1.f / DM) + EPS); float s2 = 0.f;
        GAS f32x4* xo = (GAS f32x4*)(Xout + (size_t)r * DM) + F.lane;
#pragma unroll
        for (int j = 0; j < 8; ++j) { const f32x4 w = *((const GAS f32x4*)wpost + F.lane + 64 * j); x[j] = x[j] + y[j] * r1 * w; xo[64 * j] = x[j];
            s2 += (x[j].x * x[j].x + x[j].y * x[j].y) + (x[j].z * x[j].z + x[j].w * x[j].w); }
        if (Hout) { const float r2 = 1.f / sqrtf(wave_sum(s2) * (1.f / DM) + EPS);
            GAS v2u* ho = (GAS v2u*)(Hout + (size_t)r * DM) + F.lane;
#pragma unroll
            for (int j = 0; j < 8; ++j) { const f32x4 w = *((const GAS f32x4*)wnext + F.lane + 64 * j); const f32x4 v = x[j] * r2 * w; v2u o; o.x = pk2(v.x, v.y); o.y = pk2(v.z, v.w); ho[64 * j] = o; } }
    }
}
__device__ __forceinline__ void row_first(const Frame& F, const float* Xin, float* Xout, bf16* Hout, const float* wnext) {
    const int gw = F.vcu * NWAVES + F.wave, NGW = F.G * NWAVES;
    for (int r = gw; r < S; r += NGW) {
        const GAS f32x4* xr = (const GAS f32x4*)(Xin + (size_t)r * DM) + F.lane; GAS f32x4* xo = (GAS f32x4*)(Xout + (size_t)r * DM) + F.lane;
        f32x4 x[8]; float s2 = 0.f;
#pragma unroll
        for (int j = 0; j < 8; ++j) { x[j] = xr[64 * j]; xo[64 * j] = x[j]; s2 += (x[j].x * x[j].x + x[j].y * x[j].y) + (x[j].z * x[j].z + x[j].w * x[j].w); }
        const float r2 = 1.f / sqrtf(wave_sum(s2) * (1.f / DM) + EPS);
        GAS v2u* ho = (GAS v2u*)(Hout + (size_t)r * DM) + F.lane;
#pragma unroll
        for (int j = 0; j < 8; ++j) { const f32x4 w = *((const GAS f32x4*)wnext + F.lane + 64 * j); const f32x4 v = x[j] * r2 * w; v2u o; o.x = pk2(v.x, v.y); o.y = pk2(v.z, v.w); ho[64 * j] = o; }
    }
}

#define WSL() ({ GAS unsigned char* p_ = (GAS unsigned char*)args.ws; asm volatile("" : "+s"(p_)); (unsigned char*)p_; })
#define BID() ({ int b_ = (int)blockIdx.x; asm volatile("" : "+s"(b_)); b_; })
#define GRD() ({ int g_ = (int)gridDim.x; asm volatile("" : "+s"(g_)); g_; })
#define INP(i) ({ int i_ = (i); asm volatile("" : "+s"(i_)); (const float*)(const GAS float*)args.in[i_]; })
#define PHASE_FRAME() Frame F = F0; { asm volatile("" : "+s"(F.vcu), "+s"(F.G)); int t_ = threadIdx.x; asm volatile("" : "+v"(t_)); F.tid = t_; F.lane = t_ & 63; F.wave = __builtin_amdgcn_readfirstlane(t_ >> 6); }
__global__ void __launch_bounds__(NWAVES * 64, 2) fwd(Args args) {
    extern __shared__ __attribute__((aligned(16))) unsigned char lds[];
    Frame F0;
    F0.lds = (LAS unsigned char*)lds;
    F0.MISC = (volatile LAS unsigned*)(F0.lds + MISC_OFF);
    F0.tid = threadIdx.x; F0.lane = F0.tid & 63; F0.wave = __builtin_amdgcn_readfirstlane(F0.tid >> 6);
    F0.G = gridDim.x; { const int bx = blockIdx.x; F0.vcu = (F0.G % 8 == 0) ? (bx % 8) * (F0.G / 8) + bx / 8 : bx; }
    F0.ctl = (gu32*)(args.ws + WS_CTL);
    for (int u = F0.tid; u < (LDS_BYTES - LDSCTL_OFF) / 4; u += NWAVES * 64) ((LAS unsigned*)(F0.lds + LDSCTL_OFF))[u] = 0u;
    __syncthreads();
    const int lo = args.ph_lo, hi = args.ph_hi;
    XcdBarrier bar; bar.bar = (unsigned*)(F0.ctl + CW_BAR); bar.x = 0; bar.st = nullptr;
    if (hi - lo > 1) bar = xcd_barrier_post((unsigned*)(F0.ctl + CW_BAR), F0.MISC + 8);
    int ph = 0;
#define PH_ON (lo <= ph && ph < hi)
#define PH_END do { if (lo <= ph && ph + 1 < hi) { XcdBarrier b2_ = bar; { GAS unsigned* bp_ = (GAS unsigned*)bar.bar; asm volatile("" : "+s"(bp_), "+s"(b2_.x)); b2_.bar = (unsigned*)bp_; } xcd_barrier(b2_); } ++ph; } while (0)

    if (PH_ON) {
        PHASE_FRAME(); unsigned char* ws = WSL();
        const float* w_in = INP(1); const float* w_out = INP(2); const float* f1g = INP(3); const float* f1u = INP(4); const float* f1d = INP(5);
        const float* f2g = INP(6); const float* f2u = INP(7); const float* f2d = INP(8);
        LAS float* scr = (LAS float*)(F.lds + RING_OFF + F.wave * 16384);
        const int gw = F.vcu * NWAVES + F.wave, NGW = F.G * NWAVES;
        constexpr int I_G = (DM / 64) * (DFF / 32), I_D = (DFF / 64) * (DM / 32), I_IN = (DM / 64) * (DIN / 32), I_OUT = (DM / 64) * (DM / 32);
        constexpr int I_LAYER = 6 * I_G + I_IN + I_OUT;
        static_assert(I_D == I_G, "item counts");
        for (int it = gw; it < NL * I_LAYER; it += NGW) {
            const int l = it / I_LAYER; int r = it - l * I_LAYER;
            unsigned char* wl = ws + WS_W + (size_t)l * W_LAYER;
            if (r < 2 * I_G || (r >= 3 * I_G + I_IN + I_OUT && r < 5 * I_G + I_IN + I_OUT)) {
                const bool second = r >= 2 * I_G; if (second) r -= 3 * I_G + I_IN + I_OUT;
                const bool up = r >= I_G; if (up) r -= I_G;
                const float* W = (second ? (up ? f2u : f2g) : (up ? f1u : f1g)) + (size_t)l * DM * DFF;
                const int nblk = DFF / 32, kb = r / nblk, nb = r - kb * nblk, n0 = 32 * nb;
                const int drow = (n0 >> 7) * 256 + (n0 & 127) + (up ? 128 : 0);
                p0_transpose_item(W, DM, DFF, (bf16*)(wl + (second ? W_GU2 : W_GU1)), 64 * kb, n0, drow, scr, F.lane);
            } else if (r < 3 * I_G) {
                r -= 2 * I_G; const int nblk = DM / 32, kb = r / nblk, nb = r - kb * nblk;
                p0_transpose_item(f1d + (size_t)l * DFF * DM, DFF, DM, (bf16*)(wl + W_DN1), 64 * kb, 32 * nb, 32 * nb, scr, F.lane);
            } else if (r < 3 * I_G + I_IN) {
                r -= 3 * I_G; const int nblk = DIN / 32, kb = r / nblk, nb = r - kb * nblk, n0 = 32 * nb, tile = n0 >> 8, q = n0 & 255;
                const int qq = (tile >= 15 && tile <= 18) ? (((q & 63) >> 5) * 128 + (q >> 6) * 32) : q;
                p0_transpose_item(w_in + (size_t)l * DM * DIN, DM, DIN, (bf16*)(wl + W_WIN), 64 * kb, n0, tile * 256 + qq, scr, F.lane);
            } else if (r < 3 * I_G + I_IN + I_OUT) {
                r -= 3 * I_G + I_IN; const int nblk = DM / 32, kb = r / nblk, nb = r - kb * nblk;
                p0_transpose_item(w_out + (size_t)l * DM * DM, DM, DM, (bf16*)(wl + W_WOUT), 64 * kb, 32 * nb, 32 * nb, scr, F.lane);
            } else {
                r -= 5 * I_G + I_IN + I_OUT; const int nblk = DM / 32, kb = r / nblk, nb = r - kb * nblk;
                p0_transpose_item(f2d + (size_t)l * DFF * DM, DFF, DM, (bf16*)(wl + W_DN2), 64 * kb, 32 * nb, 32 * nb, scr, F.lane);
            }
        }
        {
            float* rtab = (float*)(ws + WS_TAB + TAB_RT); float* ctab = (float*)(ws + WS_TAB + TAB_CT); float* tbt = (float*)(ws + WS_TAB + TAB_TB); float* lbs = (float*)(ws + WS_TAB + TAB_LB);
            const float* hg_lb = INP(12); const float* rel_b = INP(14);
            const int gid = F.vcu * (NWAVES * 64) + F.tid;
            if (gid < 3072) {
                const int pos = gid >> 4, j = gid & 15; const int p = pos < 128 ? pos : pos - 128;
                const float inv = 1.0f / exp2f((float)j * (1.0f / 16.0f) * 13.287712379549449f);
                const float ang = (float)p * inv;
                double rev = (double)ang * 0.15915494309189535; rev -= rint(rev); const float rv = (float)rev;
                float* dst = (pos < 128 ? rtab + pos * 32 : ctab + p * 32) + 2 * j;
                dst[0] = __builtin_amdgcn_cosf(rv); dst[1] = __builtin_amdgcn_sinf(rv);
            }
            if (gid < 12 * 257) { const int h = gid / 257, r = gid - h * 257; tbt[h * 260 + r] = rel_b[t5_bucket(r - 128) * 12 + h] * pg8::LOG2E; }
            if (gid < 1024) {
                float v[NL], mx = -INFINITY;
#pragma unroll
                for (int l = 0; l < NL; ++l) { v[l] = hg_lb[l * 1024 + gid]; mx = fmaxf(mx, v[l]); }
                float sum = 0.f;
#pragma unroll
                for (int l = 0; l < NL; ++l) { v[l] = __expf(v[l] - mx); sum += v[l]; }
                float c = 0.f; lbs[gid] = 0.f;
#pragma unroll
                for (int l = 1; l < NL; ++l) { c += v[l] / sum; lbs[l * 1024 + gid] = c; }
            }
        }
        row_first(F, INP(0), (float*)(ws + WS_X), (bf16*)(ws + WS_H), INP(9));
    }
    PH_END;

    for (int l = 0; l < NL; ++l) {
        if (PH_ON) { unsigned char* ws = WSL(); const unsigned char* wl = ws + WS_W + (size_t)l * W_LAYER;
            pg8::Gemm g{(const bf16*)(ws + WS_H), (const bf16*)(wl + W_GU1), S, NGU, DM}; pg8::StaticOrder so; so.init(S, NGU, GRD(), BID());
            pg8::EpiSwiGLU E{(bf16*)(ws + WS_ACT), DFF}; pg8::gemm_phase<pg8::EpiSwiGLU, pg8::StaticOrder, true, true>(F0.lds + RING_OFF, g, so, E); }
        PH_END;
        if (PH_ON) { unsigned char* ws = WSL(); const unsigned char* wl = ws + WS_W + (size_t)l * W_LAYER;
            pg8::Gemm g{(const bf16*)(ws + WS_ACT), (const bf16*)(wl + W_DN1), S, DM, DFF}; pg8::StaticOrder so; so.init(S, DM, GRD(), BID());
            pg8::EpiF32 E{(float*)(ws + WS_Y), DM}; pg8::gemm_phase<pg8::EpiF32, pg8::StaticOrder, true, true>(F0.lds + RING_OFF, g, so, E); }
        PH_END;
        if (PH_ON) { PHASE_FRAME(); unsigned char* ws = WSL(); const float* nw = INP(9) + (size_t)l * 6 * DM;
            row_phase(F, (float*)(ws + WS_X), (float*)(ws + WS_Y), (float*)(ws + WS_X), (bf16*)(ws + WS_H), nw + 1 * DM, nw + 2 * DM, 0.5f); }
        PH_END;
        if (PH_ON) { unsigned char* ws = WSL(); const unsigned char* wl = ws + WS_W + (size_t)l * W_LAYER;
            pg8::Gemm g{(const bf16*)(ws + WS_H), (const bf16*)(wl + W_WIN), S, DIN, DM}; pg8::StaticOrder so; so.init(S, DIN, GRD(), BID());
            float* Bb = (float*)(ws + WS_B); constexpr size_t BE = BSZ / 4;
            pg8::EpiWin E{(bf16*)(ws + WS_AQ), (bf16*)(ws + WS_AK), (bf16*)(ws + WS_AV), (bf16*)(ws + WS_CQ), (bf16*)(ws + WS_CK), (bf16*)(ws + WS_CV),
                          Bb, Bb + BE, Bb + 2 * BE, Bb + 3 * BE, Bb + 4 * BE, Bb + 5 * BE, Bb + 6 * BE,
                          (const float*)(ws + WS_TAB + TAB_LB) + l * 1024, INP(11) + l * 128, (const float*)(ws + WS_TAB + TAB_RT), (const float*)(ws + WS_TAB + TAB_CT)};
            pg8::gemm_phase<pg8::EpiWin, pg8::StaticOrder, true, true>(F0.lds + RING_OFF, g, so, E); }
        PH_END;
        if (PH_ON) {
            { unsigned char* ws = WSL(); float* Bb = (float*)(ws + WS_B); constexpr size_t BE = BSZ / 4;
              hg::pass1(GRD(), BID(), Bb + 2 * BE, Bb + BE, Bb + 4 * BE, Bb + 3 * BE, Bb + 5 * BE, Bb + 7 * BE, (float*)(ws + WS_DG), F0.lds + RING_OFF); }
            { unsigned char* ws = WSL();
              const attn_body::bf16* CQ = (const attn_body::bf16*)(ws + WS_CQ); const attn_body::bf16* CK = (const attn_body::bf16*)(ws + WS_CK); const attn_body::bf16* CV = (const attn_body::bf16*)(ws + WS_CV);
              attn_body::bf16* MIXo = (attn_body::bf16*)(ws + WS_MIX);
              const int gA = GRD(), bA = BID();
              if (gA == 256) {
                { const int u = bA, h = u >> 5, qb = u & 31, kvh = h / 3;
                  attn_body::attn_unit<8, 768, 256, 2048, 0>(qb * 256, S / 64, CQ + h * 64, CK + kvh * 64, CV + kvh * 64, MIXo + 1280 + h * 64, (char*)lds + RING_OFF); }
                { const int su = bA >> 1, half = bA & 1, u = 256 + su, h = u >> 5, qb = u & 31, kvh = h / 3;
                  float* po = (float*)(ws + WS_PO) + ((size_t)su * 2 + half) * 16384; float* pml = (float*)(ws + WS_PML) + ((size_t)su * 2 + half) * 512;
                  attn_body::attn_unit<8, 768, 256, 2048, 0, true>(qb * 256, S / 128, CQ + h * 64, CK + kvh * 64 + (size_t)half * 4096 * 256, CV + kvh * 64 + (size_t)half * 4096 * 256, MIXo, (char*)lds + RING_OFF,
                                                                  nullptr, 0.f, 0, po, pml); }
              } else {
                for (int u = bA; u < 384; u += gA) { const int h = u >> 5, qb = u & 31, kvh = h / 3;
                  attn_body::attn_unit<8, 768, 256, 2048, 0>(qb * 256, S / 64, CQ + h * 64, CK + kvh * 64, CV + kvh * 64, MIXo + 1280 + h * 64, (char*)lds + RING_OFF); }
              } }
            { unsigned char* ws = WSL();
              const attn_body::bf16* AQp = (const attn_body::bf16*)(ws + WS_AQ); const attn_body::bf16* AKp = (const attn_body::bf16*)(ws + WS_AK); const attn_body::bf16* AVp = (const attn_body::bf16*)(ws + WS_AV);
              attn_body::bf16* MIXo = (attn_body::bf16*)(ws + WS_MIX); const float* tbp = (const float*)(ws + WS_TAB + TAB_TB); const float* skp = INP(10) + l * 12;
              const int gB = GRD(); for (int u = BID(); u < 384; u += gB) { const int h = u >> 5, qb = u & 31, kvh = h / 3;
                const int t_lo = qb * 4 - 2 < 0 ? 0 : qb * 4 - 2, t_hi = qb * 4 + 6 > S / 64 ? S / 64 : qb * 4 + 6;
                attn_body::attn_unit<8, 768, 256, 2048, 1>(qb * 256, t_hi - t_lo, AQp + h * 64, AKp + kvh * 64 + (size_t)t_lo * 64 * 256, AVp + kvh * 64 + (size_t)t_lo * 64 * 256, MIXo + h * 64, (char*)lds + RING_OFF,
                                                           tbp + h * 260, skp[h] * pg8::LOG2E, t_lo * 64); } }
        }
        PH_END;
        if (PH_ON) { unsigned char* ws = WSL(); hg::scan(GRD(), ({ int v_ = F0.vcu; asm volatile("" : "+s"(v_)); v_; }), (const float*)(ws + WS_B + 7 * BSZ), (const float*)(ws + WS_DG), (float*)(ws + WS_SS)); }
        PH_END;
        if (PH_ON) { unsigned char* ws = WSL(); float* Bb = (float*)(ws + WS_B); constexpr size_t BE = BSZ / 4;
            if (GRD() == 256) {
                int t_ = threadIdx.x; asm volatile("" : "+v"(t_)); const int bM = BID(), su = bM >> 1, u = 256 + su, h = u >> 5, qb = u & 31;
                const int row = 128 * (bM & 1) + (t_ >> 2), c0 = (t_ & 3) * 16;
                const float* p0 = (const float*)(ws + WS_PO) + ((size_t)su * 2) * 16384 + row * 64 + c0; const float* p1 = p0 + 16384;
                const float* ml0 = (const float*)(ws + WS_PML) + ((size_t)su * 2) * 512 + row * 2; const float* ml1 = ml0 + 512;
                const float m0 = ml0[0], l0 = ml0[1], m1 = ml1[0], l1 = ml1[1], mm = fmaxf(m0, m1), w0 = __builtin_amdgcn_exp2f(m0 - mm), w1 = __builtin_amdgcn_exp2f(m1 - mm);
                const float inv = 1.0f / (l0 * w0 + l1 * w1), a0 = w0 * inv, a1 = w1 * inv;
                bf16* op = (bf16*)(ws + WS_MIX) + (size_t)(qb * 256 + row) * 2048 + 1280 + h * 64 + c0;
#pragma unroll
                for (int j = 0; j < 2; ++j) { const f32x4 x0 = *(const f32x4*)(p0 + 8 * j), x1 = *(const f32x4*)(p0 + 8 * j + 4), y0 = *(const f32x4*)(p1 + 8 * j), y1 = *(const f32x4*)(p1 + 8 * j + 4);
                    const f32x4 r0 = x0 * a0 + y0 * a1, r1 = x1 * a0 + y1 * a1; v4u o; o.x = pk2(r0.x, r0.y); o.y = pk2(r0.z, r0.w); o.z = pk2(r1.x, r1.y); o.w = pk2(r1.z, r1.w);
                    *(v4u*)(op + 8 * j) = o; }
            }
            hg::pass2(GRD(), BID(), Bb, Bb + BE, Bb + 2 * BE, Bb + 3 * BE, Bb + 4 * BE, Bb + 5 * BE, Bb + 6 * BE, (const float*)(ws + WS_SS), INP(13) + l * 128, (bf16*)(ws + WS_MIX), F0.lds + RING_OFF); }
        PH_END;
        if (PH_ON) { unsigned char* ws = WSL(); const unsigned char* wl = ws + WS_W + (size_t)l * W_LAYER;
            pg8::Gemm g{(const bf16*)(ws + WS_MIX), (const bf16*)(wl + W_WOUT), S, DM, DM}; pg8::StaticOrder so; so.init(S, DM, GRD(), BID());
            pg8::EpiF32 E{(float*)(ws + WS_Y), DM}; pg8::gemm_phase<pg8::EpiF32, pg8::StaticOrder, true, true>(F0.lds + RING_OFF, g, so, E); }
        PH_END;
        if (PH_ON) { PHASE_FRAME(); unsigned char* ws = WSL(); const float* nw = INP(9) + (size_t)l * 6 * DM;
            row_phase(F, (float*)(ws + WS_X), (float*)(ws + WS_Y), (float*)(ws + WS_X), (bf16*)(ws + WS_H), nw + 3 * DM, nw + 4 * DM, 1.0f); }
        PH_END;
        if (PH_ON) { unsigned char* ws = WSL(); const unsigned char* wl = ws + WS_W + (size_t)l * W_LAYER;
            pg8::Gemm g{(const bf16*)(ws + WS_H), (const bf16*)(wl + W_GU2), S, NGU, DM}; pg8::StaticOrder so; so.init(S, NGU, GRD(), BID());
            pg8::EpiSwiGLU E{(bf16*)(ws + WS_ACT), DFF}; pg8::gemm_phase<pg8::EpiSwiGLU, pg8::StaticOrder, true, true>(F0.lds + RING_OFF, g, so, E); }
        PH_END;
        if (PH_ON) { unsigned char* ws = WSL(); const unsigned char* wl = ws + WS_W + (size_t)l * W_LAYER;
            pg8::Gemm g{(const bf16*)(ws + WS_ACT), (const bf16*)(wl + W_DN2), S, DM, DFF}; pg8::StaticOrder so; so.init(S, DM, GRD(), BID());
            pg8::EpiF32 E{(float*)(ws + WS_Y), DM}; pg8::gemm_phase<pg8::EpiF32, pg8::StaticOrder, true, true>(F0.lds + RING_OFF, g, so, E); }
        PH_END;
        if (PH_ON) { PHASE_FRAME(); unsigned char* ws = WSL(); const float* nw = INP(9) + (size_t)l * 6 * DM; const bool lastl = (l == NL - 1);
            row_phase(F, (float*)(ws + WS_X), (float*)(ws + WS_Y), lastl ? (float*)(GAS float*)args.out : (float*)(ws + WS_X), lastl ? (bf16*)nullptr : (bf16*)(ws + WS_H), nw + 5 * DM, nw + 6 * DM, 0.5f); }
        PH_END;
    }
#undef PH_ON
#undef PH_END
}
constexpr int N_PHASES = 1 + NL * 12;

extern "C" void kernel_launch(void* const* d_in, const int* in_sizes, int n_in, void* d_out, int out_size, void* d_ws, size_t ws_size, hipStream_t stream) {
    static int grid = 0;
    if (grid == 0) {
        if (n_in != 15 || in_sizes[0] != S * DM || out_size != S * DM || ws_size < WS_END) { fprintf(stderr, "kernel_launch: unexpected shapes / workspace (n_in %d, in0 %d, out %d, ws %zu < %zu); nothing launched\n", n_in, n_in > 0 ? in_sizes[0] : -1, out_size, ws_size, (size_t)WS_END); grid = -1; return; }
        int dev = 0, cus = 0, per_cu = 0;
        if (hipGetDevice(&dev) != hipSuccess || hipDeviceGetAttribute(&cus, hipDeviceAttributeMultiprocessorCount, dev) != hipSuccess) { grid = -1; return; }
        if (hipFuncSetAttribute((const void*)fwd, hipFuncAttributeMaxDynamicSharedMemorySize, LDS_BYTES) != hipSuccess) { fprintf(stderr, "kernel_launch: hipFuncSetAttribute failed\n"); grid = -1; return; }
        if (hipOccupancyMaxActiveBlocksPerMultiprocessor(&per_cu, (const void*)fwd, NWAVES * 64, LDS_BYTES) != hipSuccess || per_cu < 1)
            fprintf(stderr, "kernel_launch: note: occupancy query reports %d workgroups per CU\n", per_cu);
        (void)hipGetLastError();
        grid = cus;
    }
    if (grid < 0) return;
    if (hipMemsetAsync((char*)d_ws + WS_CTL, 0, CTL_ZERO_BYTES, stream) != hipSuccess) { fprintf(stderr, "kernel_launch: memset failed\n"); return; }
    Args a{};
    for (int i = 0; i < 15; ++i) a.in[i] = (const float*)d_in[i];
    a.out = (float*)d_out; a.ws = (unsigned char*)d_ws;
#if MK_SPLIT
    for (int p = 0; p < N_PHASES; ++p) { a.ph_lo = p; a.ph_hi = p + 1; hipLaunchKernelGGL(fwd, dim3(grid), dim3(NWAVES * 64), LDS_BYTES, stream, a); }
#else
    a.ph_lo = 0; a.ph_hi = N_PHASES;
    hipLaunchKernelGGL(fwd, dim3(grid), dim3(NWAVES * 64), LDS_BYTES, stream, a);
#endif
    const hipError_t le = hipPeekAtLastError();
    if (le != hipSuccess) fprintf(stderr, "kernel_launch: launch failed: %s\n", hipGetErrorName(le));
}
```

Measured before the change: 7.247 ms.

## Store GEMM outputs and HGRN intermediates in bf16 and derive key gates from forget gates

The down-projection and W_out GEMM epilogues now write the Y buffer as bf16 instead of fp32, and the row phase reads bf16. The HGRN2 intermediates (query, value, output gate, chunk products P, scan states SS) are also stored as bf16. The separate key-gate buffers are dropped and recomputed as 1 - f from the forget gates. This roughly halves the bytes moved between phases, at the cost of lower precision in these intermediates. The recurrent state carried between chunks is now rounded to bf16, which adds accuracy risk.

```diff
diff --git a/kernel.hip b/kernel.hip
--- a/kernel.hip
+++ b/kernel.hip
@@ -53,6 +53,23 @@
     }
 };
 
+
+struct EpiBf16Y {
+    static constexpr bool PERM = true, AFTER_DRAIN = false;
+    bf16_t* O; int ldc;
+    __device__ __forceinline__ void operator()(const f32x4 (&acc)[2][2][4][2], const Unit& u, int wr, int wc, int fr, int fq) const {
+        const int row0 = u.pm * BM + wr * 64 + fr, col0 = u.pn * BM + wc * 32 + 8 * fq;
+#pragma unroll
+        for (int ai = 0; ai < 2; ++ai)
+#pragma unroll
+            for (int m = 0; m < 4; ++m) { bf16_t* rowp = O + (size_t)(row0 + ai * HALF + m * 16) * ldc + col0;
+#pragma unroll
+                for (int bj = 0; bj < 2; ++bj) { const f32x4 v0 = acc[ai][bj][m][0], v1 = acc[ai][bj][m][1];
+                    u32x4 w; w.x = cvt_pk_bf16(v0[0], v0[1]); w.y = cvt_pk_bf16(v0[2], v0[3]); w.z = cvt_pk_bf16(v1[0], v1[1]); w.w = cvt_pk_bf16(v1[2], v1[3]);
+                    *(u32x4*)(rowp + bj * HALF) = w; } }
+    }
+};
+
 struct EpiSwiGLU {
     static constexpr bool PERM = true, AFTER_DRAIN = false;
     bf16_t* O; int ldc;
@@ -75,7 +92,7 @@
 struct EpiWin {
     static constexpr bool PERM = true, AFTER_DRAIN = false;
     bf16_t *AQ, *AK, *AV, *CQ, *CK, *CV;
-    float *BQ, *KF, *FF, *KB, *FB, *BI, *SG;
+    unsigned char* Bb;
     const float* lb;
     const float* qkw;
     const float* rtab; const float* ctab;
@@ -94,29 +111,33 @@
                         *(u32x4*)(rowp + bj * HALF) = w; } }
         } else if (pn < 15) {
             const int sec = (pn - 5) >> 1, colt = ((pn - 5) & 1) * 256;
-            float* o1 = sec == 0 ? BQ : sec == 1 ? KF : sec == 2 ? KB : sec == 3 ? BI : SG;
-            float* o2 = sec == 1 ? FF : FB;
-            const float* lbp = lb + (sec == 2 ? 512 : 0);
-#pragma unroll
-            for (int bj = 0; bj < 2; ++bj) {
-                const int col = colt + bj * HALF + cl;
-                f32x4 lv0 = (f32x4){0.f, 0.f, 0.f, 0.f}, lv1 = lv0;
-                if (sec == 1 || sec == 2) { lv0 = *(const f32x4*)(lbp + col); lv1 = *(const f32x4*)(lbp + col + 4); }
-#pragma unroll
-                for (int ai = 0; ai < 2; ++ai)
-#pragma unroll
-                    for (int m = 0; m < 4; ++m) { const size_t off = (size_t)(row0 + ai * HALF + m * 16) * 512 + col;
-                        const f32x4 a0 = acc[ai][bj][m][0], a1 = acc[ai][bj][m][1];
-                        if (sec == 0 || sec == 4) { f32x4 r0, r1;
-#pragma unroll
-                            for (int i = 0; i < 4; ++i) { r0[i] = a0[i] * sigmoid_f(a0[i]); r1[i] = a1[i] * sigmoid_f(a1[i]); }
-                            *(f32x4*)(o1 + off) = r0; *(f32x4*)(o1 + off + 4) = r1;
-                        } else if (sec == 3) { *(f32x4*)(o1 + off) = a0; *(f32x4*)(o1 + off + 4) = a1;
-                        } else { f32x4 k0, k1, f0, f1;
-#pragma unroll
-                            for (int i = 0; i < 4; ++i) { const float s0 = sigmoid_f(a0[i]), s1 = sigmoid_f(a1[i]), n0 = sigmoid_f(-a0[i]), n1 = sigmoid_f(-a1[i]);
-                                f0[i] = lv0[i] + (1.f - lv0[i]) * s0; f1[i] = lv1[i] + (1.f - lv1[i]) * s1; k0[i] = (1.f - lv0[i]) * n0; k1[i] = (1.f - lv1[i]) * n1; }
-                            *(f32x4*)(o1 + off) = k0; *(f32x4*)(o1 + off + 4) = k1; *(f32x4*)(o2 + off) = f0; *(f32x4*)(o2 + off + 4) = f1; } }
+            if (sec == 1 || sec == 2) {
+                float* o2 = (float*)(Bb + ((size_t)(sec + 1) << 24)); const float* lbp = lb + (sec == 2 ? 512 : 0);
+#pragma unroll
+                for (int bj = 0; bj < 2; ++bj) { const int col = colt + bj * HALF + cl;
+                    const f32x4 lv0 = *(const f32x4*)(lbp + col), lv1 = *(const f32x4*)(lbp + col + 4);
+#pragma unroll
+                    for (int ai = 0; ai < 2; ++ai)
+#pragma unroll
+                        for (int m = 0; m < 4; ++m) { const size_t off = (size_t)(row0 + ai * HALF + m * 16) * 512 + col;
+                            const f32x4 a0 = acc[ai][bj][m][0], a1 = acc[ai][bj][m][1]; f32x4 f0, f1;
+#pragma unroll
+                            for (int i = 0; i < 4; ++i) { f0[i] = lv0[i] + (1.f - lv0[i]) * sigmoid_f(a0[i]); f1[i] = lv1[i] + (1.f - lv1[i]) * sigmoid_f(a1[i]); }
+                            *(f32x4*)(o2 + off) = f0; *(f32x4*)(o2 + off + 4) = f1; } }
+            } else {
+                bf16_t* o1 = (bf16_t*)(Bb + ((size_t)(sec == 0 ? 0 : sec - 2) << 23));
+#pragma unroll
+                for (int bj = 0; bj < 2; ++bj) { const int col = colt + bj * HALF + cl;
+#pragma unroll
+                    for (int ai = 0; ai < 2; ++ai)
+#pragma unroll
+                        for (int m = 0; m < 4; ++m) { const size_t off = (size_t)(row0 + ai * HALF + m * 16) * 512 + col;
+                            f32x4 a0 = acc[ai][bj][m][0], a1 = acc[ai][bj][m][1];
+                            if (sec != 3) {
+#pragma unroll
+                                for (int i = 0; i < 4; ++i) { a0[i] = a0[i] * sigmoid_f(a0[i]); a1[i] = a1[i] * sigmoid_f(a1[i]); } }
+                            u32x4 w; w.x = cvt_pk_bf16(a0[0], a0[1]); w.y = cvt_pk_bf16(a0[2], a0[3]); w.z = cvt_pk_bf16(a1[0], a1[1]); w.w = cvt_pk_bf16(a1[2], a1[3]);
+                            *(u32x4*)(o1 + off) = w; } }
             }
         } else {
             const bool isq = pn < 18; bf16_t* base = isq ? CQ : CK; const int ldc = isq ? 768 : 256, head = (isq ? (pn - 15) * 4 : 0) + wc;
@@ -524,7 +545,7 @@
 #define HG_DPP_ADD(v, ctrl) v += __builtin_bit_cast(float, __builtin_amdgcn_update_dpp(0, __builtin_bit_cast(int, v), ctrl, 0xF, 0xF, true))
 __device__ __forceinline__ float row16_sum(float v) { HG_DPP_ADD(v, 0xB1); HG_DPP_ADD(v, 0x4E); HG_DPP_ADD(v, 0x124); HG_DPP_ADD(v, 0x128); return v; }
 
-__device__ __forceinline__ void pass1(int G, int bid, const float* FF, const float* KF, const float* FB, const float* KB, const float* BI, float* P, float* Dg, HG_LAS unsigned char* lds) {
+__device__ __forceinline__ void pass1(int G, int bid, const float* FF, const float* FB, const unsigned short* BI, unsigned short* P, float* Dg, HG_LAS unsigned char* lds) {
     int tid_l = threadIdx.x; asm volatile("" : "+v"(tid_l));
     const int tid = tid_l, lane = tid & 63, w = __builtin_amdgcn_readfirstlane(tid >> 6), l16 = lane & 15, g = lane >> 4, c = tid & 127, qt = tid >> 7;
     constexpr int VT = 0, KT = 128 * PV, TQ = 3 * 128 * PV;
@@ -532,19 +553,19 @@
         const int h = u >> 6, seg = u & 63, tok0 = seg * SEG;
         const size_t ub = (size_t)tok0 * HW + h * 128; const int lo = 32 * qt * HW + c;
         {
-            const float* vb = BI + ub;
-#pragma unroll
-            for (int jj = 0; jj < 4; ++jj) { float x[8];
+            const unsigned short* vb = BI + ub;
+#pragma unroll
+            for (int jj = 0; jj < 4; ++jj) { unsigned x[8];
 #pragma unroll
                 for (int j = 0; j < 8; ++j) x[j] = (vb + (8 * jj + j) * HW)[lo];
-                u32x4 o; o.x = pk(x[0], x[1]); o.y = pk(x[2], x[3]); o.z = pk(x[4], x[5]); o.w = pk(x[6], x[7]);
+                u32x4 o; o.x = x[0] | (x[1] << 16); o.y = x[2] | (x[3] << 16); o.z = x[4] | (x[5] << 16); o.w = x[6] | (x[7] << 16);
                 *(HG_LAS u32x4*)(lds + VT + c * PV + (32 * qt + 8 * jj) * 2) = o; }
         }
         float kw0[32], kw1[32];
         {
             float f[32];
 #pragma unroll
-            for (int j = 0; j < 32; ++j) { f[j] = (FF + ub + j * HW)[lo]; kw0[j] = (KF + ub + j * HW)[lo]; }
+            for (int j = 0; j < 32; ++j) { f[j] = (FF + ub + j * HW)[lo]; kw0[j] = 1.0f - f[j]; }
             float run = 1.f;
 #pragma unroll
             for (int j = 31; j >= 0; --j) { kw0[j] *= run; run *= f[j]; }
@@ -553,7 +574,7 @@
         {
             float f[32];
 #pragma unroll
-            for (int j = 0; j < 32; ++j) { f[j] = (FB + ub + j * HW)[lo]; kw1[j] = (KB + ub + j * HW)[lo]; }
+            for (int j = 0; j < 32; ++j) { f[j] = (FB + ub + j * HW)[lo]; kw1[j] = 1.0f - f[j]; }
             float run = 1.f;
 #pragma unroll
             for (int j = 0; j < 32; ++j) { kw1[j] *= run; run *= f[j]; }
@@ -582,34 +603,33 @@
             for (int kk = 0; kk < 4; ++kk) bfr[kk] = *(const HG_LAS s16x8*)(lds + VT + (16 * w + l16) * PV + (32 * kk + 8 * g) * 2);
 #pragma unroll
             for (int dir = 0; dir < 2; ++dir) {
-                float* Pp = P + ((size_t)(h * 2 + dir) * NSEG + seg) * 16384 + 16 * w; const int plo = 4 * g * 128 + l16;
+                unsigned short* Pp = P + ((size_t)(h * 2 + dir) * NSEG + seg) * 16384 + (size_t)(16 * w) * 128; const int plo = l16 * 128 + 4 * g;
 #pragma unroll
                 for (int i = 0; i < 8; ++i) { f32x4 acc = (f32x4){0.f, 0.f, 0.f, 0.f};
 #pragma unroll
                     for (int kk = 0; kk < 4; ++kk) { const s16x8 a = *(const HG_LAS s16x8*)(lds + KT + dir * 128 * PV + (16 * i + l16) * PV + (32 * kk + 8 * g) * 2);
                         acc = __builtin_amdgcn_mfma_f32_16x16x32_bf16(a, bfr[kk], acc, 0, 0, 0); }
-#pragma unroll
-                    for (int r = 0; r < 4; ++r) (Pp + (16 * i + r) * 128)[plo] = acc[r]; }
+                    { u32x2 o; o.x = pk(acc[0], acc[1]); o.y = pk(acc[2], acc[3]); *(u32x2*)(Pp + 16 * i + plo) = o; } }
             }
         }
         __syncthreads();
     }
 }
 
-__device__ __forceinline__ void scan(int G, int vcu, const float* P, const float* Dg, float* SS) {
+__device__ __forceinline__ void scan(int G, int vcu, const unsigned short* P, const float* Dg, unsigned short* SS) {
     int tid_l = threadIdx.x; asm volatile("" : "+v"(tid_l));
     for (int e = vcu * 512 + tid_l; e < 8 * 16384; e += G * 512) {
-        const int hd = e >> 14, cv = e & 16383, c = cv >> 7, dir = hd & 1;
+        const int hd = e >> 14, vc = e & 16383, c = vc & 127, dir = hd & 1;
         float Sv = 0.f;
         for (int s0 = 0; s0 < NSEG; s0 += 8) { float p[8], d[8];
 #pragma unroll
-            for (int j = 0; j < 8; ++j) { const int sg = dir ? NSEG - 1 - (s0 + j) : s0 + j; p[j] = P[((size_t)hd * NSEG + sg) * 16384 + cv]; d[j] = Dg[((size_t)hd * NSEG + sg) * 128 + c]; }
-#pragma unroll
-            for (int j = 0; j < 8; ++j) { const int sg = dir ? NSEG - 1 - (s0 + j) : s0 + j; SS[((size_t)hd * NSEG + sg) * 16384 + cv] = Sv; Sv = d[j] * Sv + p[j]; } }
-    }
-}
-
-__device__ __forceinline__ void pass2(int G, int bid, const float* BQ, const float* KF, const float* FF, const float* KB, const float* FB, const float* BI, const float* SGt, const float* SS,
+            for (int j = 0; j < 8; ++j) { const int sg = dir ? NSEG - 1 - (s0 + j) : s0 + j; p[j] = __uint_as_float((unsigned)P[((size_t)hd * NSEG + sg) * 16384 + vc] << 16); d[j] = Dg[((size_t)hd * NSEG + sg) * 128 + c]; }
+#pragma unroll
+            for (int j = 0; j < 8; ++j) { const int sg = dir ? NSEG - 1 - (s0 + j) : s0 + j; SS[((size_t)hd * NSEG + sg) * 16384 + vc] = (unsigned short)(pk(Sv, 0.f) & 0xffffu); Sv = d[j] * Sv + p[j]; } }
+    }
+}
+
+__device__ __forceinline__ void pass2(int G, int bid, const unsigned short* BQ, const float* FF, const float* FB, const unsigned short* BI, const unsigned short* SGt, const unsigned short* SS,
                                       const float* gnw, unsigned short* MIX, HG_LAS unsigned char* lds) {
     int tid_l = threadIdx.x; asm volatile("" : "+v"(tid_l));
     const int tid = tid_l, lane = tid & 63, w = __builtin_amdgcn_readfirstlane(tid >> 6), l16 = lane & 15, g = lane >> 4, c = tid & 127, ch_t = tid >> 7;
@@ -617,12 +637,12 @@
     for (int u = bid; u < 4 * NSEG; u += G) {
         const int h = u >> 6, seg = u & 63, tok0 = seg * SEG;
         {
-            const float* vb = BI + (size_t)tok0 * HW + h * 128; const int lo = 32 * ch_t * HW + c;
-#pragma unroll
-            for (int jj = 0; jj < 4; ++jj) { float x[8];
+            const unsigned short* vb = BI + (size_t)tok0 * HW + h * 128; const int lo = 32 * ch_t * HW + c;
+#pragma unroll
+            for (int jj = 0; jj < 4; ++jj) { unsigned x[8];
 #pragma unroll
                 for (int j = 0; j < 8; ++j) x[j] = (vb + (8 * jj + j) * HW)[lo];
-                u32x4 o; o.x = pk(x[0], x[1]); o.y = pk(x[2], x[3]); o.z = pk(x[4], x[5]); o.w = pk(x[6], x[7]);
+                u32x4 o; o.x = x[0] | (x[1] << 16); o.y = x[2] | (x[3] << 16); o.z = x[4] | (x[5] << 16); o.w = x[6] | (x[7] << 16);
                 *(HG_LAS u32x4*)(lds + VT + c * PV + (32 * ch_t + 8 * jj) * 2) = o; }
         }
         f32x4 O[8];
@@ -630,14 +650,13 @@
         for (int i = 0; i < 8; ++i) O[i] = (f32x4){0.f, 0.f, 0.f, 0.f};
 #pragma unroll
         for (int dir = 0; dir < 2; ++dir) {
-            const float* Fp = dir ? FB : FF; const float* Kp = dir ? KB : KF;
+            const float* Fp = dir ? FB : FF;
             f32x4 St[8];
-            { const float* sp = SS + ((size_t)(h * 2 + dir) * NSEG + seg) * 16384 + 16 * w; const int lo = 4 * g * 128 + l16;
+            { const unsigned short* sp = SS + ((size_t)(h * 2 + dir) * NSEG + seg) * 16384 + (size_t)(16 * w) * 128; const int lo = l16 * 128 + 4 * g;
               asm volatile("" ::: "memory");
 #pragma unroll
-              for (int i = 0; i < 8; ++i)
-#pragma unroll
-                  for (int r = 0; r < 4; ++r) St[i][r] = (sp + (16 * i + r) * 128)[lo]; }
+              for (int i = 0; i < 8; ++i) { const u32x2 sv = *(const u32x2*)(sp + 16 * i + lo);
+                  St[i][0] = __uint_as_float(sv.x << 16); St[i][1] = __uint_as_float(sv.x & 0xffff0000u); St[i][2] = __uint_as_float(sv.y << 16); St[i][3] = __uint_as_float(sv.y & 0xffff0000u); } }
 #pragma unroll
             for (int hq = 0; hq < 2; ++hq) {
                 const int hh = dir ? 1 - hq : hq;
@@ -646,7 +665,9 @@
                     float f[16], k[16], q[16];
                     asm volatile("" ::: "memory");
 #pragma unroll
-                    for (int j = 0; j < 16; ++j) { f[j] = (Fp + ub + j * HW)[lo]; k[j] = (Kp + ub + j * HW)[lo]; q[j] = (BQ + ub + j * HW)[lo]; }
+                    for (int j = 0; j < 16; ++j) { f[j] = (Fp + ub + j * HW)[lo]; q[j] = __uint_as_float((unsigned)(BQ + ub + j * HW)[lo] << 16); }
+#pragma unroll
+                    for (int j = 0; j < 16; ++j) k[j] = 1.0f - f[j];
                     float kp[16]; float cum = 1.f, run = 1.f;
                     if (dir == 0) {
 #pragma unroll
@@ -708,14 +729,14 @@
         __syncthreads();
         {
             const float gw = gnw[16 * w + l16];
-            const float* sgb = SGt + (size_t)tok0 * HW + h * 128 + 16 * w; const int slo = 4 * g * HW + l16;
+            const unsigned short* sgb = SGt + (size_t)tok0 * HW + h * 128 + 16 * w; const int slo = 4 * g * HW + l16;
             unsigned short* mb = MIX + (size_t)tok0 * 2048 + 768 + h * 128 + 16 * w; const int mlo = 4 * g * 2048 + l16;
             asm volatile("" ::: "memory");
 #pragma unroll
             for (int cg = 0; cg < 8; ++cg) { const f32x4 rs = *(const HG_LAS f32x4*)(lds + RSTD + (16 * cg + 4 * g) * 4);
 #pragma unroll
                 for (int r = 0; r < 4; ++r) {
-                    const float y = O[cg][r] * rs[r] * gw * (sgb + (16 * cg + r) * HW)[slo];
+                    const float y = O[cg][r] * rs[r] * gw * __uint_as_float((unsigned)(sgb + (16 * cg + r) * HW)[slo] << 16);
                     (mb + (16 * cg + r) * 2048)[mlo] = (unsigned short)(pk(y, 0.f) & 0xffffu); } }
         }
         __syncthreads();
@@ -744,6 +765,7 @@
 constexpr size_t WS_MIX = WS_ACT + 88 * MiB;
 constexpr size_t WS_AQ = WS_MIX + 32 * MiB, WS_AK = WS_AQ + 12 * MiB, WS_AV = WS_AK + 4 * MiB, WS_CQ = WS_AV + 4 * MiB, WS_CK = WS_CQ + 12 * MiB, WS_CV = WS_CK + 4 * MiB;
 constexpr size_t WS_B = WS_CV + 4 * MiB;
+constexpr size_t WB_BQ = 0, WB_BI = 8 * MiB, WB_SG = 16 * MiB, WB_FF = 32 * MiB, WB_FB = 48 * MiB, WB_P = 64 * MiB;
 constexpr size_t BSZ = 16 * MiB;
 constexpr size_t WS_SS = WS_B + 9 * BSZ;
 constexpr size_t WS_DG = WS_SS + 32 * MiB;
@@ -882,13 +904,14 @@
 
 struct Args { const float* in[15]; float* out; unsigned char* ws; int ph_lo, ph_hi; };
 
-__device__ __forceinline__ void row_phase(const Frame& F, const float* X, const float* Y, float* Xout, bf16* Hout, const float* wpost, const float* wnext, float coef) {
+__device__ __forceinline__ void row_phase(const Frame& F, const float* X, const bf16* Y, float* Xout, bf16* Hout, const float* wpost, const float* wnext, float coef) {
     const int gw = F.vcu * NWAVES + F.wave, NGW = F.G * NWAVES;
     for (int r = gw; r < S; r += NGW) {
-        const GAS f32x4* yr = (const GAS f32x4*)(Y + (size_t)r * DM) + F.lane; const GAS f32x4* xr = (const GAS f32x4*)(X + (size_t)r * DM) + F.lane;
+        const GAS v2u* yr = (const GAS v2u*)(Y + (size_t)r * DM) + F.lane; const GAS f32x4* xr = (const GAS f32x4*)(X + (size_t)r * DM) + F.lane;
         f32x4 y[8], x[8]; float s = 0.f;
 #pragma unroll
-        for (int j = 0; j < 8; ++j) { y[j] = yr[64 * j]; x[j] = xr[64 * j]; s += (y[j].x * y[j].x + y[j].y * y[j].y) + (y[j].z * y[j].z + y[j].w * y[j].w); }
+        for (int j = 0; j < 8; ++j) { const v2u yb = yr[64 * j]; y[j] = (f32x4){__uint_as_float(yb.x << 16), __uint_as_float(yb.x & 0xffff0000u), __uint_as_float(yb.y << 16), __uint_as_float(yb.y & 0xffff0000u)};
+            x[j] = xr[64 * j]; s += (y[j].x * y[j].x + y[j].y * y[j].y) + (y[j].z * y[j].z + y[j].w * y[j].w); }
         const float r1 = coef / sqrtf(wave_sum(s) * (1.f / DM) + EPS); float s2 = 0.f;
         GAS f32x4* xo = (GAS f32x4*)(Xout + (size_t)r * DM) + F.lane;
 #pragma unroll
@@ -1006,22 +1029,22 @@
         PH_END;
         if (PH_ON) { unsigned char* ws = WSL(); const unsigned char* wl = ws + WS_W + (size_t)l * W_LAYER;
             pg8::Gemm g{(const bf16*)(ws + WS_ACT), (const bf16*)(wl + W_DN1), S, DM, DFF}; pg8::StaticOrder so; so.init(S, DM, GRD(), BID());
-            pg8::EpiF32 E{(float*)(ws + WS_Y), DM}; pg8::gemm_phase<pg8::EpiF32, pg8::StaticOrder, true, true>(F0.lds + RING_OFF, g, so, E); }
+            pg8::EpiBf16Y E{(bf16*)(ws + WS_Y), DM}; pg8::gemm_phase<pg8::EpiBf16Y, pg8::StaticOrder, true, true>(F0.lds + RING_OFF, g, so, E); }
         PH_END;
         if (PH_ON) { PHASE_FRAME(); unsigned char* ws = WSL(); const float* nw = INP(9) + (size_t)l * 6 * DM;
-            row_phase(F, (float*)(ws + WS_X), (float*)(ws + WS_Y), (float*)(ws + WS_X), (bf16*)(ws + WS_H), nw + 1 * DM, nw + 2 * DM, 0.5f); }
+            row_phase(F, (float*)(ws + WS_X), (const bf16*)(ws + WS_Y), (float*)(ws + WS_X), (bf16*)(ws + WS_H), nw + 1 * DM, nw + 2 * DM, 0.5f); }
         PH_END;
         if (PH_ON) { unsigned char* ws = WSL(); const unsigned char* wl = ws + WS_W + (size_t)l * W_LAYER;
             pg8::Gemm g{(const bf16*)(ws + WS_H), (const bf16*)(wl + W_WIN), S, DIN, DM}; pg8::StaticOrder so; so.init(S, DIN, GRD(), BID());
-            float* Bb = (float*)(ws + WS_B); constexpr size_t BE = BSZ / 4;
+            unsigned char* Bb = ws + WS_B;
             pg8::EpiWin E{(bf16*)(ws + WS_AQ), (bf16*)(ws + WS_AK), (bf16*)(ws + WS_AV), (bf16*)(ws + WS_CQ), (bf16*)(ws + WS_CK), (bf16*)(ws + WS_CV),
-                          Bb, Bb + BE, Bb + 2 * BE, Bb + 3 * BE, Bb + 4 * BE, Bb + 5 * BE, Bb + 6 * BE,
+                          Bb,
                           (const float*)(ws + WS_TAB + TAB_LB) + l * 1024, INP(11) + l * 128, (const float*)(ws + WS_TAB + TAB_RT), (const float*)(ws + WS_TAB + TAB_CT)};
             pg8::gemm_phase<pg8::EpiWin, pg8::StaticOrder, true, true>(F0.lds + RING_OFF, g, so, E); }
         PH_END;
         if (PH_ON) {
-            { unsigned char* ws = WSL(); float* Bb = (float*)(ws + WS_B); constexpr size_t BE = BSZ / 4;
-              hg::pass1(GRD(), BID(), Bb + 2 * BE, Bb + BE, Bb + 4 * BE, Bb + 3 * BE, Bb + 5 * BE, Bb + 7 * BE, (float*)(ws + WS_DG), F0.lds + RING_OFF); }
+            { unsigned char* ws = WSL(); unsigned char* Bb = ws + WS_B;
+              hg::pass1(GRD(), BID(), (const float*)(Bb + WB_FF), (const float*)(Bb + WB_FB), (const bf16*)(Bb + WB_BI), (bf16*)(Bb + WB_P), (float*)(ws + WS_DG), F0.lds + RING_OFF); }
             { unsigned char* ws = WSL();
               const attn_body::bf16* CQ = (const attn_body::bf16*)(ws + WS_CQ); const attn_body::bf16* CK = (const attn_body::bf16*)(ws + WS_CK); const attn_body::bf16* CV = (const attn_body::bf16*)(ws + WS_CV);
               attn_body::bf16* MIXo = (attn_body::bf16*)(ws + WS_MIX);
@@ -1046,9 +1069,9 @@
                                                            tbp + h * 260, skp[h] * pg8::LOG2E, t_lo * 64); } }
         }
         PH_END;
-        if (PH_ON) { unsigned char* ws = WSL(); hg::scan(GRD(), ({ int v_ = F0.vcu; asm volatile("" : "+s"(v_)); v_; }), (const float*)(ws + WS_B + 7 * BSZ), (const float*)(ws + WS_DG), (float*)(ws + WS_SS)); }
+        if (PH_ON) { unsigned char* ws = WSL(); hg::scan(GRD(), ({ int v_ = F0.vcu; asm volatile("" : "+s"(v_)); v_; }), (const bf16*)(ws + WS_B + WB_P), (const float*)(ws + WS_DG), (bf16*)(ws + WS_SS)); }
         PH_END;
-        if (PH_ON) { unsigned char* ws = WSL(); float* Bb = (float*)(ws + WS_B); constexpr size_t BE = BSZ / 4;
+        if (PH_ON) { unsigned char* ws = WSL(); unsigned char* Bb = ws + WS_B;
             if (GRD() == 256) {
                 int t_ = threadIdx.x; asm volatile("" : "+v"(t_)); const int bM = BID(), su = bM >> 1, u = 256 + su, h = u >> 5, qb = u & 31;
                 const int row = 128 * (bM & 1) + (t_ >> 2), c0 = (t_ & 3) * 16;
@@ -1062,14 +1085,14 @@
                     const f32x4 r0 = x0 * a0 + y0 * a1, r1 = x1 * a0 + y1 * a1; v4u o; o.x = pk2(r0.x, r0.y); o.y = pk2(r0.z, r0.w); o.z = pk2(r1.x, r1.y); o.w = pk2(r1.z, r1.w);
                     *(v4u*)(op + 8 * j) = o; }
             }
-            hg::pass2(GRD(), BID(), Bb, Bb + BE, Bb + 2 * BE, Bb + 3 * BE, Bb + 4 * BE, Bb + 5 * BE, Bb + 6 * BE, (const float*)(ws + WS_SS), INP(13) + l * 128, (bf16*)(ws + WS_MIX), F0.lds + RING_OFF); }
+            hg::pass2(GRD(), BID(), (const bf16*)(Bb + WB_BQ), (const float*)(Bb + WB_FF), (const float*)(Bb + WB_FB), (const bf16*)(Bb + WB_BI), (const bf16*)(Bb + WB_SG), (const bf16*)(ws + WS_SS), INP(13) + l * 128, (bf16*)(ws + WS_MIX), F0.lds + RING_OFF); }
         PH_END;
         if (PH_ON) { unsigned char* ws = WSL(); const unsigned char* wl = ws + WS_W + (size_t)l * W_LAYER;
             pg8::Gemm g{(const bf16*)(ws + WS_MIX), (const bf16*)(wl + W_WOUT), S, DM, DM}; pg8::StaticOrder so; so.init(S, DM, GRD(), BID());
-            pg8::EpiF32 E{(float*)(ws + WS_Y), DM}; pg8::gemm_phase<pg8::EpiF32, pg8::StaticOrder, true, true>(F0.lds + RING_OFF, g, so, E); }
+            pg8::EpiBf16Y E{(bf16*)(ws + WS_Y), DM}; pg8::gemm_phase<pg8::EpiBf16Y, pg8::StaticOrder, true, true>(F0.lds + RING_OFF, g, so, E); }
         PH_END;
         if (PH_ON) { PHASE_FRAME(); unsigned char* ws = WSL(); const float* nw = INP(9) + (size_t)l * 6 * DM;
-            row_phase(F, (float*)(ws + WS_X), (float*)(ws + WS_Y), (float*)(ws + WS_X), (bf16*)(ws + WS_H), nw + 3 * DM, nw + 4 * DM, 1.0f); }
+            row_phase(F, (float*)(ws + WS_X), (const bf16*)(ws + WS_Y), (float*)(ws + WS_X), (bf16*)(ws + WS_H), nw + 3 * DM, nw + 4 * DM, 1.0f); }
         PH_END;
         if (PH_ON) { unsigned char* ws = WSL(); const unsigned char* wl = ws + WS_W + (size_t)l * W_LAYER;
             pg8::Gemm g{(const bf16*)(ws + WS_H), (const bf16*)(wl + W_GU2), S, NGU, DM}; pg8::StaticOrder so; so.init(S, NGU, GRD(), BID());
@@ -1077,10 +1100,10 @@
         PH_END;
         if (PH_ON) { unsigned char* ws = WSL(); const unsigned char* wl = ws + WS_W + (size_t)l * W_LAYER;
             pg8::Gemm g{(const bf16*)(ws + WS_ACT), (const bf16*)(wl + W_DN2), S, DM, DFF}; pg8::StaticOrder so; so.init(S, DM, GRD(), BID());
-            pg8::EpiF32 E{(float*)(ws + WS_Y), DM}; pg8::gemm_phase<pg8::EpiF32, pg8::StaticOrder, true, true>(F0.lds + RING_OFF, g, so, E); }
+            pg8::EpiBf16Y E{(bf16*)(ws + WS_Y), DM}; pg8::gemm_phase<pg8::EpiBf16Y, pg8::StaticOrder, true, true>(F0.lds + RING_OFF, g, so, E); }
         PH_END;
         if (PH_ON) { PHASE_FRAME(); unsigned char* ws = WSL(); const float* nw = INP(9) + (size_t)l * 6 * DM; const bool lastl = (l == NL - 1);
-            row_phase(F, (float*)(ws + WS_X), (float*)(ws + WS_Y), lastl ? (float*)(GAS float*)args.out : (float*)(ws + WS_X), lastl ? (bf16*)nullptr : (bf16*)(ws + WS_H), nw + 5 * DM, nw + 6 * DM, 0.5f); }
+            row_phase(F, (float*)(ws + WS_X), (const bf16*)(ws + WS_Y), lastl ? (float*)(GAS float*)args.out : (float*)(ws + WS_X), lastl ? (bf16*)nullptr : (bf16*)(ws + WS_H), nw + 5 * DM, nw + 6 * DM, 0.5f); }
         PH_END;
     }
 #undef PH_ON
```

Result: faster. 7.053 ms (-2.7%).
